# Kernel optimization log

Measured on AMD Instinct MI355X. Metric: run time of the kernel, lower is better.

Reference implementation:

```python
"""Two layers of a bidirectional hybrid encoder trunk (Griffin-style parallel gated branches).

Each layer: x += W_out( sum_b sigmoid(G_b h) * P_b(branch_b(h)) ),  h = RMSNorm(x)
  branch A: windowed grouped-query attention (+-128 tokens, banded 128-query blocks),
            per-head QK RMS-norm, learned per-head sink logit, shared T5 relative bias
  branch B: bidirectional gated linear attention (GLA), chunked, low-rank data-dependent
            decay per direction, per-head RMS-norm and swish output gate
  branch M: cross-attention (4 heads) into memory tokens, per-head QK RMS-norm
then x += SwiGLU(RMSNorm(x)).

Inputs:  x (BATCH, SEQ, D_MODEL) f32, mem (BATCH, N_MEM, D_MODEL) f32, parameters.
Output:  (BATCH, SEQ, D_MODEL).
"""
import math
import jax
import jax.numpy as jnp
from jax import lax
import numpy as np

D_MODEL = 1024
BATCH = 8
SEQ = 4096
DEPTH = 2

N_MEM = 256
H_A = 8
KVH_A = 2
G_A = H_A // KVH_A
DH_A = 64
WINDOW = 128
BLOCK = 128
KEY_SPAN = BLOCK + 2 * WINDOW
N_BUCKETS = 32
MAX_DISTANCE = 128
H_B = 4
DK_B = 64
DV_B = 128
GLA_RANK = 16
GLA_CHUNK = 64
GLA_NORMALIZER = 16.0
H_M = 4
DH_M = 128
BRANCH_W = 512
N_BRANCH = 3
D_FF = -(-8 * D_MODEL // (3 * 256)) * 256
EPS = 1e-6
NEG_INF = -1e30
IN_SIZES = (H_A * DH_A, KVH_A * DH_A, KVH_A * DH_A, H_B * DK_B, H_B * DK_B, H_B * DV_B, H_B * DV_B, 2 * GLA_RANK, H_M * DH_M, N_BRANCH * D_MODEL)
D_IN = sum(IN_SIZES)


def rmsnorm(x, g):
    xf = x.astype(jnp.float32)
    y = xf * lax.rsqrt(jnp.mean(xf * xf, axis=-1, keepdims=True) + EPS)
    return (y * g.astype(jnp.float32)).astype(x.dtype)


def t5_bucket(rel):
    nb = N_BUCKETS // 2
    max_exact = nb // 2
    ret = (rel > 0).astype(jnp.int32) * nb
    n = jnp.abs(rel)
    nf = jnp.maximum(n, 1).astype(jnp.float32)
    large = max_exact + (jnp.log(nf / max_exact) / math.log(MAX_DISTANCE / max_exact) * (nb - max_exact)).astype(jnp.int32)
    large = jnp.minimum(large, nb - 1)
    return ret + jnp.where(n < max_exact, n, large)


def window_attention(q, k, v, bias, sink):
    Bn, S = q.shape[0], q.shape[1]
    nblk = S // BLOCK
    pad = ((0, 0), (WINDOW, WINDOW), (0, 0), (0, 0))
    k_pad = jnp.pad(k, pad)
    v_pad = jnp.pad(v, pad)
    q_blocks = q.reshape(Bn, nblk, BLOCK, KVH_A, G_A, DH_A).swapaxes(0, 1)
    t = jnp.arange(BLOCK)[:, None]
    j = jnp.arange(KEY_SPAN)[None, :]
    in_band = jnp.abs(j - WINDOW - t) <= WINDOW
    scale = DH_A ** -0.5
    sink_f = sink.astype(jnp.float32)[:, :, None]

    def one_block(args):
        qb, i = args
        start = i * BLOCK
        kb = lax.dynamic_slice_in_dim(k_pad, start, KEY_SPAN, axis=1)
        vb = lax.dynamic_slice_in_dim(v_pad, start, KEY_SPAN, axis=1)
        kpos = start - WINDOW + jnp.arange(KEY_SPAN)
        valid = in_band & ((kpos >= 0) & (kpos < S))[None, :]
        s = jnp.einsum('bqhgd,bkhd->bhgqk', qb, kb).astype(jnp.float32) * scale + bias
        s = jnp.where(valid, s, NEG_INF)
        m = jnp.maximum(jnp.max(s, axis=-1), sink_f)
        p = jnp.exp(s - m[..., None])
        denom = jnp.sum(p, axis=-1) + jnp.exp(sink_f - m)
        o = jnp.einsum('bhgqk,bkhd->bqhgd', p.astype(v.dtype), vb)
        return o / denom.transpose(0, 3, 1, 2)[..., None].astype(o.dtype)

    out = lax.map(one_block, (q_blocks, jnp.arange(nblk)))
    return out.swapaxes(0, 1).reshape(Bn, S, H_A * DH_A)


def gla_chunked(q, k, v, log_a, strict):
    Bn, S, H, DK = q.shape
    DV = v.shape[-1]
    N = S // GLA_CHUNK

    def to_chunks(t):
        return t.astype(jnp.float32).reshape(Bn, N, GLA_CHUNK, H, t.shape[-1]).transpose(1, 0, 3, 2, 4)

    qc, kc, vc, gc = to_chunks(q), to_chunks(k), to_chunks(v), to_chunks(log_a)
    b = jnp.cumsum(gc, axis=3)
    b_last = b[:, :, :, -1:, :]
    qd = qc * jnp.exp(b)
    kd = kc * jnp.exp(-b)
    k_end = kc * jnp.exp(b_last - b)
    mask = jnp.tril(jnp.ones((GLA_CHUNK, GLA_CHUNK), dtype=bool), k=-1 if strict else 0)
    attn = jnp.where(mask, jnp.einsum('nbhcd,nbhsd->nbhcs', qd, kd), 0.0)
    o_intra = jnp.einsum('nbhcs,nbhse->nbhce', attn, vc)
    u = jnp.einsum('nbhsd,nbhse->nbhde', k_end, vc)
    decay = jnp.exp(b_last[:, :, :, 0, :])

    def step(state, inp):
        d, u_n = inp
        return state * d[..., None] + u_n, state

    _, s_prev = lax.scan(step, jnp.zeros((Bn, H, DK, DV), jnp.float32), (decay, u))
    o_inter = jnp.einsum('nbhcd,nbhde->nbhce', qd, s_prev)
    o = (o_intra + o_inter).transpose(1, 0, 3, 2, 4).reshape(Bn, S, H, DV)
    return o.astype(v.dtype)


def gla_branch(q, k, v, og, lr, w_up, b_dec, g_norm):
    Bn, S = q.shape[0], q.shape[1]
    q = q.reshape(Bn, S, H_B, DK_B) * (DK_B ** -0.5)
    k = k.reshape(Bn, S, H_B, DK_B)
    v = v.reshape(Bn, S, H_B, DV_B)
    logits = jnp.einsum('bsjr,jrk->bsjk', lr.reshape(Bn, S, 2, GLA_RANK).astype(jnp.float32), w_up.astype(jnp.float32)) + b_dec.astype(jnp.float32)
    la = (jax.nn.log_sigmoid(logits) / GLA_NORMALIZER).reshape(Bn, S, 2, H_B, DK_B)
    o_fwd = gla_chunked(q, k, v, la[:, :, 0], strict=False)
    flip = lambda t: jnp.flip(t, axis=1)
    o_bwd = flip(gla_chunked(flip(q), flip(k), flip(v), flip(la[:, :, 1]), strict=True))
    o = rmsnorm(o_fwd + o_bwd, g_norm).reshape(Bn, S, H_B * DV_B)
    return o * jax.nn.silu(og)


def memory_attention(q, k, v):
    Bn, S = q.shape[0], q.shape[1]
    s = jnp.einsum('bshd,bmhd->bhsm', q, k).astype(jnp.float32) * (DH_M ** -0.5)
    p = jax.nn.softmax(s, axis=-1).astype(v.dtype)
    return jnp.einsum('bhsm,bmhd->bshd', p, v).reshape(Bn, S, H_M * DH_M)


def setup_inputs(seed: int = 0) -> dict:
    key = jax.random.key(seed)
    ks = jax.random.split(key, 20)
    f32 = jnp.float32

    def nrm(k, shape, scale):
        return jax.random.normal(k, shape, f32) * scale

    def gain(k, shape):
        return 1.0 + 0.02 * jax.random.normal(k, shape, f32)

    return {
        'x': nrm(ks[0], (BATCH, SEQ, D_MODEL), 1.0),
        'mem': nrm(ks[1], (BATCH, N_MEM, D_MODEL), 1.0),
        'rel_bias': nrm(ks[2], (N_BUCKETS, H_A), 0.5),
        'norm_mix_g': gain(ks[3], (DEPTH, D_MODEL)),
        'norm_ffn_g': gain(ks[4], (DEPTH, D_MODEL)),
        'norm_mem_g': gain(ks[5], (DEPTH, D_MODEL)),
        'w_in': nrm(ks[6], (DEPTH, D_MODEL, D_IN), D_MODEL ** -0.5),
        'q_norm_a': gain(ks[7], (DEPTH, DH_A)),
        'k_norm_a': gain(ks[8], (DEPTH, DH_A)),
        'sink_a': nrm(ks[9], (DEPTH, H_A), 0.5),
        'w_decay_up': nrm(ks[10], (DEPTH, 2, GLA_RANK, H_B * DK_B), GLA_RANK ** -0.5),
        'b_decay': nrm(ks[11], (DEPTH, 2, H_B * DK_B), 0.1),
        'gla_norm_g': gain(ks[12], (DEPTH, DV_B)),
        'w_mem_kv': nrm(ks[13], (DEPTH, D_MODEL, 2 * H_M * DH_M), D_MODEL ** -0.5),
        'q_norm_m': gain(ks[14], (DEPTH, DH_M)),
        'k_norm_m': gain(ks[15], (DEPTH, DH_M)),
        'w_branch': nrm(ks[16], (DEPTH, N_BRANCH, BRANCH_W, D_MODEL), BRANCH_W ** -0.5),
        'w_out': nrm(ks[17], (DEPTH, D_MODEL, D_MODEL), 0.5 * D_MODEL ** -0.5),
        'w_ffn_in': nrm(ks[18], (DEPTH, D_MODEL, 2 * D_FF), D_MODEL ** -0.5),
        'w_ffn_out': nrm(ks[19], (DEPTH, D_FF, D_MODEL), 0.5 * D_FF ** -0.5),
    }


def reference(x, mem, rel_bias, norm_mix_g, norm_ffn_g, norm_mem_g, w_in, q_norm_a, k_norm_a, sink_a, w_decay_up, b_decay, gla_norm_g, w_mem_kv, q_norm_m, k_norm_m, w_branch, w_out, w_ffn_in, w_ffn_out):
    Bn, S, _ = x.shape
    n_mem = mem.shape[1]
    t = jnp.arange(BLOCK)[:, None]
    j = jnp.arange(KEY_SPAN)[None, :]
    rel = j - WINDOW - t
    band_bias = rel_bias[t5_bucket(rel)].astype(jnp.float32)
    band_bias = band_bias.transpose(2, 0, 1).reshape(KVH_A, G_A, BLOCK, KEY_SPAN)
    split_at = np.cumsum(IN_SIZES)[:-1].tolist()

    for l in range(DEPTH):
        h = rmsnorm(x, norm_mix_g[l])
        proj = h @ w_in[l]
        qa, ka, va, qb, kb, vb, gb, lr, qm, gl = jnp.split(proj, split_at, axis=-1)

        qa = rmsnorm(qa.reshape(Bn, S, KVH_A, G_A, DH_A), q_norm_a[l])
        ka = rmsnorm(ka.reshape(Bn, S, KVH_A, DH_A), k_norm_a[l])
        va = va.reshape(Bn, S, KVH_A, DH_A)
        o_a = window_attention(qa, ka, va, band_bias, sink_a[l].reshape(KVH_A, G_A))

        o_b = gla_branch(qb, kb, vb, gb, lr, w_decay_up[l], b_decay[l], gla_norm_g[l])

        mn = rmsnorm(mem, norm_mem_g[l])
        km, vm = jnp.split(mn @ w_mem_kv[l], 2, axis=-1)
        qm = rmsnorm(qm.reshape(Bn, S, H_M, DH_M), q_norm_m[l])
        km = rmsnorm(km.reshape(Bn, n_mem, H_M, DH_M), k_norm_m[l])
        o_m = memory_attention(qm, km, vm.reshape(Bn, n_mem, H_M, DH_M))

        branches = jnp.stack([o_a, o_b, o_m], axis=2)
        gates = jax.nn.sigmoid(gl.reshape(Bn, S, N_BRANCH, D_MODEL))
        merged = jnp.sum(gates * jnp.einsum('bsjc,jcd->bsjd', branches, w_branch[l]), axis=2)
        x = x + merged @ w_out[l]

        h2 = rmsnorm(x, norm_ffn_g[l])
        gate, up = jnp.split(h2 @ w_ffn_in[l], 2, axis=-1)
        x = x + (jax.nn.silu(gate) * up) @ w_ffn_out[l]
    return x
```

## Files before the change

### kernel.hip

```cpp
#include <hip/hip_runtime.h>
#include <cstdio>
#include <cstdint>

#ifndef MK_N_LAUNCHES
#define MK_N_LAUNCHES 1
#endif

#define LAS __attribute__((address_space(3)))
#define GAS __attribute__((address_space(1)))
typedef unsigned short bf16_t;
typedef short bf16x8 __attribute__((ext_vector_type(8)));
typedef short s16x4 __attribute__((ext_vector_type(4)));
typedef short v4i16_t __attribute__((ext_vector_type(4)));
typedef float f32x2 __attribute__((ext_vector_type(2)));
typedef float f32x4 __attribute__((ext_vector_type(4)));
typedef float f32x16 __attribute__((ext_vector_type(16)));
typedef unsigned u32x2 __attribute__((ext_vector_type(2)));
typedef unsigned u32x4 __attribute__((ext_vector_type(4)));
typedef __bf16 bf16x2_t __attribute__((ext_vector_type(2)));

constexpr int DM = 1024, BATCH = 8, SEQ = 4096, T = BATCH * SEQ, NMEM = 256, TMEM = BATCH * NMEM;
constexpr int DFF = 2816, DIN = 5920;
constexpr float EPS = 1e-6f, LOG2E = 1.4426950408889634f;
constexpr int NPH = 17;

constexpr size_t MiB = 1u << 20;
constexpr size_t WS_CTL = 0;
constexpr size_t WS_SS = 512 * 1024;
constexpr size_t WS_MSS = 1 * MiB;
constexpr size_t WS_BIAS = 1 * MiB + 64 * 1024;
constexpr size_t WS_PAR = 1 * MiB + 128 * 1024;
constexpr int PAR_GKA = 0, PAR_SINK = 64, PAR_GKM = 128, PAR_GLAG = 256, PAR_BDEC = 384, PAR_WDU = 896, PAR_LAYER = 896 + 8192;
constexpr size_t WS_DEC = 2 * MiB;
constexpr size_t WS_KVM = 3 * MiB;
constexpr size_t WS_MB = 11 * MiB;
constexpr size_t WS_W = 16 * MiB;
constexpr size_t W_INA = 0, W_ING = 6 * MiB, W_MKV = 12 * MiB, W_BR = 14 * MiB, W_OUT = 17 * MiB, W_FI = 19 * MiB, W_FO = 30 * MiB, W_LAYER = 35 * MiB + 512 * 1024;
constexpr size_t WS_XB = 88 * MiB;
constexpr size_t WS_QA = 152 * MiB;
constexpr size_t WS_OB = 184 * MiB;
constexpr size_t WS_QM = 216 * MiB;
constexpr size_t WS_KA = 248 * MiB, WS_VA = 256 * MiB;
constexpr size_t WS_QB = 264 * MiB, WS_KB = 280 * MiB;
constexpr size_t WS_VB = 296 * MiB, WS_OG = 328 * MiB;
constexpr size_t WS_LR = 360 * MiB;
constexpr size_t WS_QD = 362 * MiB;
constexpr size_t WS_U = 394 * MiB;
constexpr size_t WS_OI = 458 * MiB;
constexpr size_t WS_OT = 264 * MiB;
constexpr size_t WS_G = 248 * MiB;
constexpr size_t WS_MG = 440 * MiB;
constexpr size_t WS_H = 248 * MiB;
constexpr size_t WS_END = 512 * MiB;
static_assert(WS_OI + 32 * MiB <= WS_END && WS_MG + 64 * MiB <= WS_END && WS_W + 2 * W_LAYER <= WS_XB && WS_G + 192 * MiB <= WS_MG && WS_H + 176 * MiB <= WS_END, "ws map");

constexpr int CW_BAR = 4096;

constexpr int RING_BYTES = 131072;
constexpr int MISC_OFF = RING_BYTES;
constexpr int WSF_OFF = RING_BYTES + 1024;
constexpr int LDS_BYTES = 147456;

__device__ __forceinline__ unsigned cvtpk(float lo, float hi) { f32x2 v = {lo, hi}; bf16x2_t b = __builtin_convertvector(v, bf16x2_t); return __builtin_bit_cast(unsigned, b); }
__device__ __forceinline__ float bflo(unsigned w) { return __uint_as_float(w << 16); }
__device__ __forceinline__ float bfhi(unsigned w) { return __uint_as_float(w & 0xffff0000u); }
__device__ __forceinline__ float ex2(float x) { return __builtin_amdgcn_exp2f(x); }
__device__ __forceinline__ float sigmoidf_(float x) { return __builtin_amdgcn_rcpf(1.0f + ex2(-x * LOG2E)); }
__device__ __forceinline__ float siluf_(float x) { return x * sigmoidf_(x); }
__device__ __forceinline__ int crow(int r, int hi) { return (r & 3) + 8 * (r >> 2) + 4 * hi; }
__device__ __forceinline__ float swapmax(float v) { auto rr = __builtin_amdgcn_permlane32_swap(__float_as_uint(v), __float_as_uint(v), false, false); return fmaxf(__uint_as_float(rr[0]), __uint_as_float(rr[1])); }
__device__ __forceinline__ float swapsum(float v) { auto rr = __builtin_amdgcn_permlane32_swap(__float_as_uint(v), __float_as_uint(v), false, false); return __uint_as_float(rr[0]) + __uint_as_float(rr[1]); }
__device__ __forceinline__ s16x4 vtr(const LAS char* p) { return __builtin_bit_cast(s16x4, __builtin_amdgcn_ds_read_tr16_b64_v4i16((LAS v4i16_t*)p)); }
#define MFMA32(a, b, c) __builtin_amdgcn_mfma_f32_32x32x16_bf16((a), (b), (c), 0, 0, 0)
__device__ __forceinline__ bf16x8 pack8(const f32x16& x, int s) {
    u32x4 p; p.x = cvtpk(x[8 * s], x[8 * s + 1]); p.y = cvtpk(x[8 * s + 2], x[8 * s + 3]); p.z = cvtpk(x[8 * s + 4], x[8 * s + 5]); p.w = cvtpk(x[8 * s + 6], x[8 * s + 7]);
    return __builtin_bit_cast(bf16x8, p);
}
__device__ __forceinline__ bf16x8 mk8(s16x4 lo, s16x4 hi) { return (bf16x8){lo[0], lo[1], lo[2], lo[3], hi[0], hi[1], hi[2], hi[3]}; }

__device__ __forceinline__ int opaque_v(int v) { asm volatile("" : "+v"(v)); return v; }
namespace pg8 {
constexpr int BM = 256, BK = 64, HALF = 128, HTB = HALF * BK * 2, NXCD = 8, WGM = 8;
__host__ __device__ __forceinline__ int lds_byte(int r, int c) { const int st = (r >> 4) * 2 + (c >> 5), rr = r & 15, cc = c & 31, ob = rr * 64 + cc * 2; return st * 1024 + (ob ^ (((ob >> 9) & 1) << 5)); }
__host__ __device__ __forceinline__ void stage_rc(int b, int& R, int& C) { const int st = b / 1024, sb = b % 1024, swz = sb ^ (((sb >> 9) & 1) << 5); R = (st >> 1) * 16 + swz / 64; C = (st & 1) * 32 + (swz % 64) / 2; }
__host__ __device__ __forceinline__ int perm32(int rho) { const int n = rho >> 4, i = rho & 15; return 8 * (i >> 2) + 4 * n + (i & 3); }

struct Unit { int pm, pn, sub; unsigned aoff, boff; };
struct Gemm { const bf16_t* A; const bf16_t* Bt; int lda, ldb, K; };

struct Sched {
    int nM, nN, nSub, nwg, G, c; unsigned a_pm, a_sub, b_pn, b_sub;
    __device__ void init(int M, int N, int nSub_, int G_, int c_, unsigned a_pm_, unsigned a_sub_, unsigned b_pn_, unsigned b_sub_) {
        nM = M / BM; nN = N / BM; nSub = nSub_; nwg = nM * nN; G = G_; c = c_; a_pm = a_pm_; a_sub = a_sub_; b_pn = b_pn_; b_sub = b_sub_; }
    __device__ bool next(int i, Unit& u) const {
        const int round = i / nSub, sub = i - round * nSub;
        const long L = (long)round * G + c; if (L >= nwg) return false;
        int wgid = (int)L; { const int q = nwg / NXCD, r = nwg % NXCD, xcd = wgid % NXCD, off = wgid / NXCD; wgid = (xcd < r ? xcd * (q + 1) : r * (q + 1) + (xcd - r) * q) + off; }
        const int nig = WGM * nN, gid = wgid / nig, fm = gid * WGM, gsz = (nM - fm) < WGM ? (nM - fm) : WGM;
        u.pm = fm + ((wgid % nig) % gsz); u.pn = (wgid % nig) / gsz; u.sub = sub;
        u.aoff = (unsigned)u.pm * a_pm + (unsigned)sub * a_sub; u.boff = (unsigned)u.pn * b_pn + (unsigned)sub * b_sub; return true;
    }
};

template <class Epi, bool ALIGN_EPI, bool SP2>
__device__ __forceinline__ void gemm_phase(LAS unsigned char* lds, const Gemm g, const Sched& S, const Epi& E) {
    const int tid = opaque_v(threadIdx.x), wid = __builtin_amdgcn_readfirstlane(tid >> 6), lane = tid & 63, wr = wid >> 2, wc = wid & 3, fr = lane & 15, fq = lane >> 4;
    const int K = g.K, nt = K / BK;
    unsigned voffA[2], voffB[2];
#pragma unroll
    for (int i = 0; i < 2; ++i) { int R, C; stage_rc(tid * 16 + i * 8192, R, C); const int Rb = (R & ~31) + perm32(R & 31);
        voffA[i] = (unsigned)(R * g.lda + C) * 2u; voffB[i] = (unsigned)(Rb * g.ldb + C) * 2u; }
    const size_t kstep = (size_t)(BK * 2);
    const size_t hstepA = (size_t)HALF * g.lda * 2, hstepB = (size_t)HALF * g.ldb * 2;
    const unsigned ldsw = (unsigned)wid * 1024u;
    const int aoff = lds_byte(wr * 64 + fr, fq * 8), boff = lds_byte(wc * 32 + fr, fq * 8);
#define PG8_SA(b, h) (((b) * 2 + (h)) * HTB)
#define PG8_SB(b, h) ((4 + (b) * 2 + (h)) * HTB)
#define PG8_STAGE(bufoff, gbase, voff) do { _Pragma("unroll") for (int _i = 0; _i < 2; ++_i) \
        __builtin_amdgcn_global_load_lds((const unsigned*)((const char*)(gbase) + (voff)[_i]), (LAS unsigned*)(lds + (bufoff) + ldsw + _i * 8192), 16, 0, 0); } while (0)
#define PG8_LDA(dst, b, h) do { _Pragma("unroll") for (int m = 0; m < 4; ++m) _Pragma("unroll") for (int k = 0; k < 2; ++k) dst[m][k] = *(const LAS bf16x8*)(lds + PG8_SA(b, h) + aoff + m * 2048 + k * 1024); } while (0)
#define PG8_LDB(dst, b, h) do { _Pragma("unroll") for (int n = 0; n < 2; ++n) _Pragma("unroll") for (int k = 0; k < 2; ++k) dst[n][k] = *(const LAS bf16x8*)(lds + PG8_SB(b, h) + boff + n * 2048 + k * 1024); } while (0)
#define PG8_MMA(ai, bj, At, Bt) do { __builtin_amdgcn_s_setprio(1); _Pragma("unroll") for (int m = 0; m < 4; ++m) _Pragma("unroll") for (int n = 0; n < 2; ++n) _Pragma("unroll") for (int k = 0; k < 2; ++k) \
        acc[ai][bj][m][n] = __builtin_amdgcn_mfma_f32_16x16x32_bf16(Bt[n][k], At[m][k], acc[ai][bj][m][n], 0, 0, 0); __builtin_amdgcn_s_setprio(0); } while (0)
#define PG8_WAIT_V(n) asm volatile("s_waitcnt vmcnt(" #n ")" ::: "memory")
#define PG8_WAIT_L(n) asm volatile("s_waitcnt lgkmcnt(" #n ")" ::: "memory")
#define PG8_BAR __builtin_amdgcn_s_barrier()
#define PG8_SCHED __builtin_amdgcn_sched_barrier(0)
    Unit cur, nxt; int ui = 0;
    if (!S.next(0, cur)) return;
    f32x4 acc[2][2][4][2];
#pragma unroll
    for (int a = 0; a < 2; ++a)
#pragma unroll
        for (int b = 0; b < 2; ++b)
#pragma unroll
            for (int m = 0; m < 4; ++m)
#pragma unroll
                for (int n = 0; n < 2; ++n) acc[a][b][m][n] = (f32x4){0.f, 0.f, 0.f, 0.f};
    bf16x8 At[4][2], B0[2][2], B1[2][2];
    const char* cA = (const char*)g.A + cur.aoff; const char* cB = (const char*)g.Bt + cur.boff;
    if constexpr (SP2) {
        PG8_STAGE(PG8_SB(0, 0), cB, voffB); PG8_STAGE(PG8_SB(0, 1), cB + hstepB, voffB); PG8_STAGE(PG8_SA(0, 0), cA, voffA); PG8_STAGE(PG8_SA(0, 1), cA + hstepA, voffA);
        if (wr == 1) PG8_BAR;
        PG8_WAIT_V(2); PG8_BAR;
        PG8_STAGE(PG8_SB(1, 0), cB + kstep, voffB); PG8_STAGE(PG8_SA(1, 0), cA + kstep, voffA); PG8_STAGE(PG8_SB(1, 1), cB + hstepB + kstep, voffB);
        PG8_WAIT_V(6); PG8_BAR;
    } else {
        PG8_STAGE(PG8_SB(0, 0), cB, voffB); PG8_STAGE(PG8_SA(0, 0), cA, voffA); PG8_STAGE(PG8_SB(0, 1), cB + hstepB, voffB); PG8_STAGE(PG8_SA(0, 1), cA + hstepA, voffA);
        if (wr == 1) PG8_BAR;
        PG8_WAIT_V(4); PG8_BAR;
        PG8_STAGE(PG8_SB(1, 0), cB + kstep, voffB); PG8_STAGE(PG8_SA(1, 0), cA + kstep, voffA); PG8_STAGE(PG8_SB(1, 1), cB + hstepB + kstep, voffB);
        PG8_WAIT_V(6); PG8_BAR;
    }
    for (;;) {
        const bool has_next = S.next(ui + 1, nxt);
        const char* nA = has_next ? (const char*)g.A + nxt.aoff : cA; const char* nB = has_next ? (const char*)g.Bt + nxt.boff : cB;
        for (int t = 0; t < nt; t += 2) {
            const bool last = (t == nt - 2);
            const char* a1 = cA + (size_t)(t + 1) * kstep;
            const char* a2 = last ? nA : cA + (size_t)(t + 2) * kstep; const char* b2 = last ? nB : cB + (size_t)(t + 2) * kstep;
            const char* a3 = a2 + kstep; const char* b3 = b2 + kstep;
            if constexpr (SP2) {
            PG8_LDB(B0, 0, 0); PG8_LDB(B1, 0, 1); PG8_SCHED; PG8_LDA(At, 0, 0); PG8_STAGE(PG8_SA(1, 1), a1 + hstepA, voffA);
            PG8_WAIT_V(8); PG8_WAIT_L(0); PG8_BAR; PG8_MMA(0, 0, At, B0); PG8_MMA(0, 1, At, B1); PG8_BAR; PG8_SCHED;
            PG8_LDA(At, 0, 1); PG8_STAGE(PG8_SB(0, 0), b2, voffB); PG8_STAGE(PG8_SB(0, 1), b2 + hstepB, voffB); PG8_STAGE(PG8_SA(0, 0), a2, voffA);
            PG8_WAIT_V(8); PG8_WAIT_L(0); PG8_BAR; PG8_MMA(1, 0, At, B0); PG8_MMA(1, 1, At, B1); PG8_BAR; PG8_SCHED;
            PG8_LDB(B0, 1, 0); PG8_LDB(B1, 1, 1); PG8_SCHED; PG8_LDA(At, 1, 0); PG8_STAGE(PG8_SA(0, 1), a2 + hstepA, voffA);
            PG8_WAIT_V(8); PG8_WAIT_L(0); PG8_BAR; PG8_MMA(0, 0, At, B0); PG8_MMA(0, 1, At, B1); PG8_BAR; PG8_SCHED;
            PG8_LDA(At, 1, 1); PG8_STAGE(PG8_SB(1, 0), b3, voffB); PG8_STAGE(PG8_SB(1, 1), b3 + hstepB, voffB); PG8_STAGE(PG8_SA(1, 0), a3, voffA);
            PG8_WAIT_V(8); PG8_WAIT_L(0); PG8_BAR; PG8_MMA(1, 0, At, B0); PG8_MMA(1, 1, At, B1); PG8_BAR; PG8_SCHED;
            } else {
            PG8_LDB(B0, 0, 0); PG8_SCHED; PG8_LDA(At, 0, 0); PG8_STAGE(PG8_SA(1, 1), a1 + hstepA, voffA);
            PG8_WAIT_L(8); PG8_BAR; PG8_WAIT_L(0); PG8_MMA(0, 0, At, B0); PG8_BAR; PG8_SCHED;
            PG8_LDB(B1, 0, 1); PG8_STAGE(PG8_SB(0, 0), b2, voffB);
            PG8_BAR; PG8_WAIT_L(0); PG8_MMA(0, 1, At, B1); PG8_BAR;
            PG8_LDA(At, 0, 1); PG8_STAGE(PG8_SA(0, 0), a2, voffA);
            PG8_BAR; PG8_WAIT_L(0); PG8_MMA(1, 0, At, B0); PG8_BAR; PG8_SCHED;
            PG8_STAGE(PG8_SB(0, 1), b2 + hstepB, voffB);
            PG8_WAIT_V(6); PG8_BAR; PG8_MMA(1, 1, At, B1); PG8_BAR;
            PG8_LDB(B0, 1, 0); PG8_SCHED; PG8_LDA(At, 1, 0); PG8_STAGE(PG8_SA(0, 1), a2 + hstepA, voffA);
            PG8_WAIT_L(8); PG8_BAR; PG8_WAIT_L(0); PG8_MMA(0, 0, At, B0); PG8_BAR; PG8_SCHED;
            PG8_LDB(B1, 1, 1); PG8_STAGE(PG8_SB(1, 0), b3, voffB);
            PG8_BAR; PG8_WAIT_L(0); PG8_MMA(0, 1, At, B1); PG8_BAR;
            PG8_LDA(At, 1, 1); PG8_STAGE(PG8_SA(1, 0), a3, voffA);
            PG8_BAR; PG8_WAIT_L(0); PG8_MMA(1, 0, At, B0); PG8_BAR; PG8_SCHED;
            PG8_STAGE(PG8_SB(1, 1), b3 + hstepB, voffB);
            PG8_WAIT_V(6); PG8_BAR; PG8_MMA(1, 1, At, B1); PG8_BAR;
            }
        }
        if constexpr (ALIGN_EPI) { if (wr == 0) PG8_BAR; }
        const bool keep = E(acc, cur, wr, wc, fr, fq);
        if (!has_next) break;
        if (!keep) {
#pragma unroll
        for (int a = 0; a < 2; ++a)
#pragma unroll
            for (int b = 0; b < 2; ++b)
#pragma unroll
                for (int m = 0; m < 4; ++m)
#pragma unroll
                    for (int n = 0; n < 2; ++n) acc[a][b][m][n] = (f32x4){0.f, 0.f, 0.f, 0.f};
        }
        cur = nxt; cA = nA; cB = nB; ++ui;
        if constexpr (ALIGN_EPI) { if (wr == 1) PG8_BAR; }
    }
    PG8_WAIT_V(0);
    if constexpr (!ALIGN_EPI) { if (wr == 0) PG8_BAR; }
    PG8_BAR;
#undef PG8_SA
#undef PG8_SB
#undef PG8_STAGE
#undef PG8_LDA
#undef PG8_LDB
#undef PG8_MMA
#undef PG8_WAIT_V
#undef PG8_WAIT_L
#undef PG8_BAR
#undef PG8_SCHED
}
}
typedef f32x4 Acc[2][2][4][2];
using pg8::Unit;

__device__ __forceinline__ void st8(bf16_t* p, const f32x4 a, const f32x4 b) { u32x4 w; w.x = cvtpk(a[0], a[1]); w.y = cvtpk(a[2], a[3]); w.z = cvtpk(b[0], b[1]); w.w = cvtpk(b[2], b[3]); *(u32x4*)p = w; }

struct EpiQKV {
    unsigned char* ws; const float* ss; const float* gka;
    __device__ __forceinline__ bool operator()(Acc& acc, const Unit& u, int wr, int wc, int fr, int fq) const {
        const int G = 4 * u.pn + wc;
        if (G >= 45) return false;
        unsigned dmib; int ld, g0, op;
        if (G < 8) { dmib = WS_QA / MiB; ld = 512; g0 = 0; op = 1; }
        else if (G < 10) { dmib = WS_KA / MiB; ld = 128; g0 = 8; op = 2; }
        else if (G < 12) { dmib = WS_VA / MiB; ld = 128; g0 = 10; op = 0; }
        else if (G < 16) { dmib = WS_QB / MiB; ld = 256; g0 = 12; op = 3; }
        else if (G < 20) { dmib = WS_KB / MiB; ld = 256; g0 = 16; op = 0; }
        else if (G < 28) { dmib = WS_VB / MiB; ld = 512; g0 = 20; op = 0; }
        else if (G < 36) { dmib = WS_OG / MiB; ld = 512; g0 = 28; op = 4; }
        else if (G < 44) { dmib = WS_QM / MiB; ld = 512; g0 = 36; op = 0; }
        else { dmib = WS_LR / MiB; ld = 32; g0 = 44; op = 5; }
        bf16_t* base = (bf16_t*)(ws + (size_t)dmib * MiB); const int col = 64 * (G - g0);
        f32x4 gk[2][2];
#pragma unroll
        for (int bj = 0; bj < 2; ++bj)
#pragma unroll
            for (int n = 0; n < 2; ++n) {
                gk[bj][n] = (f32x4){1.f, 1.f, 1.f, 1.f};
                if (op == 2) { const int d = 32 * bj + 8 * fq + 4 * n; gk[bj][n] = *(const f32x4*)(gka + d); }
            }
        const int row0 = u.pm * 256 + wr * 64 + fr;
#pragma unroll
        for (int ai = 0; ai < 2; ++ai)
#pragma unroll
            for (int m = 0; m < 4; ++m) {
                const int row = row0 + ai * 128 + m * 16;
                const float rs = __builtin_amdgcn_rsqf(ss[row] * (1.0f / DM) + EPS);
                f32x4 v[2][2];
#pragma unroll
                for (int bj = 0; bj < 2; ++bj)
#pragma unroll
                    for (int n = 0; n < 2; ++n) v[bj][n] = acc[ai][bj][m][n] * rs;
                if (op == 1 || op == 2) {
                    float s = 0.f;
#pragma unroll
                    for (int bj = 0; bj < 2; ++bj)
#pragma unroll
                        for (int n = 0; n < 2; ++n) { const f32x4 x = v[bj][n]; s += (x[0] * x[0] + x[1] * x[1]) + (x[2] * x[2] + x[3] * x[3]); }
                    s += __shfl_xor(s, 16); s += __shfl_xor(s, 32);
                    const float r2 = __builtin_amdgcn_rsqf(s * (1.0f / 64.0f) + EPS);
#pragma unroll
                    for (int bj = 0; bj < 2; ++bj)
#pragma unroll
                        for (int n = 0; n < 2; ++n) v[bj][n] = v[bj][n] * r2 * gk[bj][n];
                } else if (op == 3) {
#pragma unroll
                    for (int bj = 0; bj < 2; ++bj)
#pragma unroll
                        for (int n = 0; n < 2; ++n) v[bj][n] = v[bj][n] * 0.125f;
                } else if (op == 4) {
#pragma unroll
                    for (int bj = 0; bj < 2; ++bj)
#pragma unroll
                        for (int n = 0; n < 2; ++n)
#pragma unroll
                            for (int e = 0; e < 4; ++e) v[bj][n][e] = siluf_(v[bj][n][e]);
                }
                bf16_t* rp = base + (size_t)row * ld + col + 8 * fq;
                st8(rp, v[0][0], v[0][1]);
                if (op != 5) st8(rp + 32, v[1][0], v[1][1]);
            }
        return false;
    }
};
template <int ACT> struct EpiRowScale {
    bf16_t* O; int ldc; size_t sub_stride; const float* ss;
    __device__ __forceinline__ bool operator()(Acc& acc, const Unit& u, int wr, int wc, int fr, int fq) const {
        const int row0 = u.pm * 256 + wr * 64 + fr, col0 = u.pn * 256 + wc * 32 + 8 * fq;
        bf16_t* base = O + (size_t)u.sub * sub_stride;
#pragma unroll
        for (int ai = 0; ai < 2; ++ai)
#pragma unroll
            for (int m = 0; m < 4; ++m) {
                const int row = row0 + ai * 128 + m * 16;
                const float rs = __builtin_amdgcn_rsqf(ss[row] * (1.0f / DM) + EPS);
#pragma unroll
                for (int bj = 0; bj < 2; ++bj) {
                    f32x4 a = acc[ai][bj][m][0] * rs, b = acc[ai][bj][m][1] * rs;
                    if (ACT == 1) {
#pragma unroll
                        for (int e = 0; e < 4; ++e) { a[e] = sigmoidf_(a[e]); b[e] = sigmoidf_(b[e]); }
                    }
                    st8(base + (size_t)row * ldc + col0 + bj * 128, a, b);
                }
            }
        return false;
    }
};
struct EpiMerge {
    const bf16_t* GT; bf16_t* O;
    __device__ __forceinline__ bool operator()(Acc& acc, const Unit& u, int wr, int wc, int fr, int fq) const {
        const int row0 = u.pm * 256 + wr * 64 + fr, col0 = u.pn * 256 + wc * 32 + 8 * fq;
        const int sub = u.sub;
#pragma unroll
        for (int ai = 0; ai < 2; ++ai)
#pragma unroll
            for (int m = 0; m < 4; ++m) {
                const int row = row0 + ai * 128 + m * 16;
#pragma unroll
                for (int bj = 0; bj < 2; ++bj) {
                    const bf16_t* gp = GT + (size_t)row * 3072 + sub * 1024 + col0 + bj * 128;
                    const u32x4 ga = *(const u32x4*)gp;
                    float f[8] = {bflo(ga.x), bfhi(ga.x), bflo(ga.y), bfhi(ga.y), bflo(ga.z), bfhi(ga.z), bflo(ga.w), bfhi(ga.w)};
                    if (sub < 2) {
                        const u32x4 gb = *(const u32x4*)(gp + 1024);
                        const float d[8] = {bflo(gb.x), bfhi(gb.x), bflo(gb.y), bfhi(gb.y), bflo(gb.z), bfhi(gb.z), bflo(gb.w), bfhi(gb.w)};
#pragma unroll
                        for (int e = 0; e < 8; ++e) f[e] = f[e] * __builtin_amdgcn_rcpf(fmaxf(d[e], 1e-30f));
                    }
                    f32x4 a = acc[ai][bj][m][0], b = acc[ai][bj][m][1];
#pragma unroll
                    for (int e = 0; e < 4; ++e) { a[e] *= f[e]; b[e] *= f[4 + e]; }
                    acc[ai][bj][m][0] = a; acc[ai][bj][m][1] = b;
                    if (sub == 2) st8(O + (size_t)row * DM + col0 + bj * 128, a, b);
                }
            }
        return sub < 2;
    }
};
struct EpiRes {
    const float* xin; float* xout; bf16_t* XB; float* ss;
    __device__ __forceinline__ bool operator()(Acc& acc, const Unit& u, int wr, int wc, int fr, int fq) const {
        const int row0 = u.pm * 256 + wr * 64 + fr, col0 = u.pn * 256 + wc * 32 + 8 * fq;
#pragma unroll
        for (int ai = 0; ai < 2; ++ai)
#pragma unroll
            for (int m = 0; m < 4; ++m) {
                const int row = row0 + ai * 128 + m * 16; float s = 0.f;
#pragma unroll
                for (int bj = 0; bj < 2; ++bj) {
                    const size_t off = (size_t)row * DM + col0 + bj * 128;
                    const f32x4 a = *(const f32x4*)(xin + off) + acc[ai][bj][m][0], b = *(const f32x4*)(xin + off + 4) + acc[ai][bj][m][1];
                    *(f32x4*)(xout + off) = a; *(f32x4*)(xout + off + 4) = b;
                    if (XB) { st8(XB + off, a, b); s += (a[0] * a[0] + a[1] * a[1]) + (a[2] * a[2] + a[3] * a[3]) + (b[0] * b[0] + b[1] * b[1]) + (b[2] * b[2] + b[3] * b[3]); }
                }
                if (XB) { s += __shfl_xor(s, 16); s += __shfl_xor(s, 32); if (fq == 0) atomicAdd(ss + row, s); }
            }
        return false;
    }
};
struct EpiFFN {
    bf16_t* H; const float* ss;
    __device__ __forceinline__ bool operator()(Acc& acc, const Unit& u, int wr, int wc, int fr, int fq) const {
        const int row0 = u.pm * 256 + wr * 64 + fr, col0 = u.pn * 128 + wc * 32 + 8 * fq;
#pragma unroll
        for (int ai = 0; ai < 2; ++ai)
#pragma unroll
            for (int m = 0; m < 4; ++m) {
                const int row = row0 + ai * 128 + m * 16;
                const float rs = __builtin_amdgcn_rsqf(ss[row] * (1.0f / DM) + EPS);
                f32x4 h[2];
#pragma unroll
                for (int n = 0; n < 2; ++n)
#pragma unroll
                    for (int e = 0; e < 4; ++e) { const float gt = acc[ai][0][m][n][e] * rs, up = acc[ai][1][m][n][e] * rs; h[n][e] = siluf_(gt) * up; }
                st8(H + (size_t)row * DFF + col0, h[0], h[1]);
            }
        return false;
    }
};

typedef GAS unsigned gu32;
#define XB_TMO      128
#define XB_XCNT(j)  (256  + 64 * (j))
#define XB_XSUB(j)  (1280 + 64 * (j))
#define XB_XGEN(j)  (2304 + 64 * (j))
#define XB_TOP      3328
#define XB_TOPGEN   3392
#define XCD_BAR_WORDS 3456
#define XB_SPIN_CAP (1u << 22)
__device__ __forceinline__ unsigned xb_ld(unsigned* p)              { return __hip_atomic_load(p, __ATOMIC_RELAXED, __HIP_MEMORY_SCOPE_AGENT); }
__device__ __forceinline__ unsigned xb_add(unsigned* p, unsigned v) { return __hip_atomic_fetch_add(p, v, __ATOMIC_RELAXED, __HIP_MEMORY_SCOPE_AGENT); }
__device__ __forceinline__ unsigned xb_xcc_id() { return (unsigned)__builtin_amdgcn_s_getreg((3 << 11) | 20) & 0xFu; }
#define XB_SPIN(cond, bar) do { unsigned _sp = 0; while (cond) { __builtin_amdgcn_s_sleep(1); \
    if ((++_sp & 255u) == 0u) { if (xb_ld(&(bar)[XB_TMO])) break; if (_sp > XB_SPIN_CAP) { atomicAdd(&(bar)[XB_TMO], 1u); break; } } } } while (0)
struct XcdBarrier { unsigned* bar; unsigned x; volatile LAS unsigned* st; };
__device__ __forceinline__ XcdBarrier xcd_barrier_post(unsigned* bar, volatile LAS unsigned* st) {
    XcdBarrier b; b.bar = bar; b.x = xb_xcc_id(); b.st = st;
    if (threadIdx.x == 0) (void)xb_add(&bar[XB_XCNT(b.x)], 1u);
    return b;
}
__device__ __forceinline__ void xcd_barrier_complete(unsigned* bar, unsigned x, unsigned& nloc, unsigned& nx) {
    const unsigned G = gridDim.x * gridDim.y * gridDim.z;
    unsigned sum, cnt, mine, sp = 0u;
    for (;;) {
        sum = 0u; cnt = 0u; mine = 0u;
#pragma unroll
        for (unsigned j = 0; j < 16; ++j) { const unsigned c = xb_ld(&bar[XB_XCNT(j)]); sum += c; cnt += (c > 0u) ? 1u : 0u; mine = (j == x) ? c : mine; }
        if (sum == G) break;
        __builtin_amdgcn_s_sleep(1);
        if ((++sp & 255u) == 0u) { if (xb_ld(&bar[XB_TMO])) break; if (sp > XB_SPIN_CAP) { atomicAdd(&bar[XB_TMO], 1u); break; } }
    }
    nloc = mine > 0u ? mine : 1u; nx = cnt > 0u ? cnt : 1u;
}
__device__ __forceinline__ void xcd_barrier(const XcdBarrier& b) {
    asm volatile("s_waitcnt vmcnt(0)" ::: "memory");
    __syncthreads();
    if (threadIdx.x == 0) {
        unsigned* bar = b.bar;
        __builtin_amdgcn_s_waitcnt(0);
        unsigned nloc = b.st[0], nx = b.st[1];
        if (nloc == 0u) { xcd_barrier_complete(bar, b.x, nloc, nx); b.st[0] = nloc; b.st[1] = nx; }
        const unsigned old = xb_add(&bar[XB_XSUB(b.x)], 1u);
        const unsigned gen = old / nloc;
        if (old + 1u == (gen + 1u) * nloc) {
            __builtin_amdgcn_fence(__ATOMIC_RELEASE, "agent");
            asm volatile("s_waitcnt vmcnt(0)" ::: "memory");
            const unsigned og = xb_add(&bar[XB_TOP], 1u);
            const unsigned tg = og / nx;
            if (og + 1u == (tg + 1u) * nx) xb_add(&bar[XB_TOPGEN], 1u);
            else XB_SPIN(xb_ld(&bar[XB_TOPGEN]) == tg, bar);
            __builtin_amdgcn_fence(__ATOMIC_ACQUIRE, "agent");
            xb_add(&bar[XB_XGEN(b.x)], 1u);
            asm volatile("s_waitcnt vmcnt(0)" ::: "memory");
        } else {
            XB_SPIN(xb_ld(&bar[XB_XGEN(b.x)]) == gen, bar);
            __builtin_amdgcn_fence(__ATOMIC_ACQUIRE, "agent");
            asm volatile("s_waitcnt vmcnt(0)" ::: "memory");
        }
    }
    __syncthreads();
}

struct Args { const float* in[20]; float* out; unsigned char* ws; int ph_lo, ph_hi; };
struct Frame {
    LAS unsigned char* lds; unsigned char* ws; int tid, lane, wave, G, bid;
    float* out;
};
__device__ __forceinline__ const float* par(const Frame& F, int l, int off) { return (const float*)(F.ws + WS_PAR) + l * PAR_LAYER + off; }
enum { I_X = 0, I_MEM, I_RELB, I_NMIX, I_NFFN, I_NMEM, I_WIN, I_QNA, I_KNA, I_SINK, I_WDU, I_BDEC, I_GLAG, I_WMKV, I_QNM, I_KNM, I_WBR, I_WOUT, I_WFI, I_WFO };

__device__ __forceinline__ float wave_sum(float v) {
#pragma unroll
    for (int o = 1; o < 64; o <<= 1) v += __shfl_xor(v, o);
    return v;
}

__device__ __forceinline__ void tr_item(const float* W, int ldw, int s0, int k0, bf16_t* Bt, int ldb, int n0, int kd0, const float* gain, LAS float* scr, int lane) {
#pragma unroll 8
    for (int i = 0; i < 32; ++i) { const int kk = 2 * i + (lane >> 5); float v = 0.f; if (s0 >= 0) { v = W[(size_t)(k0 + kk) * ldw + s0 + (lane & 31)]; if (gain) v *= gain[k0 + kk]; } scr[kk * 33 + (lane & 31)] = v; }
    asm volatile("s_waitcnt lgkmcnt(0)" ::: "memory");
    const int c = lane & 7;
#pragma unroll
    for (int j = 0; j < 4; ++j) { const int n = (lane >> 3) + 8 * j; const LAS float* s = scr + (8 * c) * 33 + n;
        u32x4 o; o.x = cvtpk(s[0 * 33], s[1 * 33]); o.y = cvtpk(s[2 * 33], s[3 * 33]); o.z = cvtpk(s[4 * 33], s[5 * 33]); o.w = cvtpk(s[6 * 33], s[7 * 33]);
        *(u32x4*)(Bt + (size_t)(n0 + n) * ldb + kd0 + k0 + 8 * c) = o; }
    asm volatile("s_waitcnt lgkmcnt(0)" ::: "memory");
}
__device__ __forceinline__ int ina_src(int n0) {
    const int pn = n0 >> 8, c = n0 & 255, bj = c >> 7, wc = (c >> 5) & 3;
    const int x = 64 * (4 * pn + wc) + 32 * bj;
    if (x < 2304) return x;
    if (x < 2816) return x + 32;
    if (x < 2848) return 2304 + (x - 2816);
    return -1;
}
__device__ __forceinline__ void p0_prologue(Frame& F, const Args& A) {
    LAS float* scr = (LAS float*)(F.lds + F.wave * 16384);
    const int gw = F.bid * 8 + F.wave, NGW = F.G * 8;
    constexpr int I_A = 96 * 16, I_G = 96 * 16, I_M = 32 * 16, I_B = 3 * 32 * 8, I_O = 32 * 16, I_FI = 176 * 16, I_FO = 32 * 44;
    constexpr int I_LAYER = I_A + I_G + I_M + I_B + I_O + I_FI + I_FO;
    for (int it = gw; it < 2 * I_LAYER; it += NGW) {
        const int l = it / I_LAYER; int r = it - l * I_LAYER;
        unsigned char* wl = F.ws + WS_W + (size_t)l * W_LAYER;
        if (r < I_A) { const int nb = r >> 4, kb = r & 15; tr_item(A.in[I_WIN] + (size_t)l * DM * DIN, DIN, ina_src(32 * nb), 64 * kb, (bf16_t*)(wl + W_INA), DM, 32 * nb, 0, A.in[I_NMIX] + l * DM, scr, F.lane); continue; } r -= I_A;
        if (r < I_G) { const int nb = r >> 4, kb = r & 15; tr_item(A.in[I_WIN] + (size_t)l * DM * DIN, DIN, 2848 + 32 * nb, 64 * kb, (bf16_t*)(wl + W_ING), DM, 32 * nb, 0, A.in[I_NMIX] + l * DM, scr, F.lane); continue; } r -= I_G;
        if (r < I_M) { const int nb = r >> 4, kb = r & 15; tr_item(A.in[I_WMKV] + (size_t)l * DM * 1024, 1024, 32 * nb, 64 * kb, (bf16_t*)(wl + W_MKV), DM, 32 * nb, 0, A.in[I_NMEM] + l * DM, scr, F.lane); continue; } r -= I_M;
        if (r < I_B) { const int j = r / 256, q = r % 256, nb = q >> 3, kb = q & 7; tr_item(A.in[I_WBR] + ((size_t)l * 3 + j) * 512 * DM, DM, 32 * nb, 64 * kb, (bf16_t*)(wl + W_BR), 1536, 32 * nb, 512 * j, nullptr, scr, F.lane); continue; } r -= I_B;
        if (r < I_O) { const int nb = r >> 4, kb = r & 15; tr_item(A.in[I_WOUT] + (size_t)l * DM * DM, DM, 32 * nb, 64 * kb, (bf16_t*)(wl + W_OUT), DM, 32 * nb, 0, nullptr, scr, F.lane); continue; } r -= I_O;
        if (r < I_FI) { const int nb = r >> 4, kb = r & 15, n0 = 32 * nb; const int src = 2816 * ((n0 >> 7) & 1) + 128 * (n0 >> 8) + (n0 & 127);
            tr_item(A.in[I_WFI] + (size_t)l * DM * 2 * DFF, 2 * DFF, src, 64 * kb, (bf16_t*)(wl + W_FI), DM, n0, 0, A.in[I_NFFN] + l * DM, scr, F.lane); continue; } r -= I_FI;
        { const int nb = r / 44, kb = r % 44; tr_item(A.in[I_WFO] + (size_t)l * DFF * DM, DM, 32 * nb, 64 * kb, (bf16_t*)(wl + W_FO), DFF, 32 * nb, 0, nullptr, scr, F.lane); }
    }
    for (int m = gw; m < T + TMEM; m += NGW) {
        const bool ism = m >= T; const int r = ism ? m - T : m;
        const f32x4* xr = (const f32x4*)((ism ? A.in[I_MEM] : A.in[I_X]) + (size_t)r * DM) + F.lane;
        bf16_t* orow = (bf16_t*)(F.ws + (ism ? WS_MB : WS_XB)) + (size_t)r * DM;
        f32x4* xo = (f32x4*)(F.out + (size_t)r * DM) + F.lane;
        float s = 0.f;
#pragma unroll
        for (int j = 0; j < 4; ++j) { const f32x4 v = xr[64 * j]; if (!ism) xo[64 * j] = v; s += (v.x * v.x + v.y * v.y) + (v.z * v.z + v.w * v.w);
            u32x2 w; w.x = cvtpk(v.x, v.y); w.y = cvtpk(v.z, v.w); *(u32x2*)(orow + 256 * j + 4 * F.lane) = w; }
        s = wave_sum(s);
        if (F.lane == 0) ((float*)(F.ws + (ism ? WS_MSS : WS_SS)))[r] = s;
    }
    if (F.bid == 1) {
        for (int i = F.tid; i < 2 * PAR_LAYER; i += 512) {
            const int l = i / PAR_LAYER, o = i % PAR_LAYER; float v = 0.f;
            if (o < 64) v = A.in[I_QNA][l * 64 + o] * A.in[I_KNA][l * 64 + o] * (0.125f * LOG2E);
            else if (o < 72) v = A.in[I_SINK][l * 8 + (o - 64)] * LOG2E;
            else if (o < 128) v = 0.f;
            else if (o < 256) v = A.in[I_QNM][l * 128 + (o - 128)] * A.in[I_KNM][l * 128 + (o - 128)] * (0.08838834764831845f * LOG2E);
            else if (o < 384) v = A.in[I_GLAG][l * 128 + (o - 256)];
            else if (o < 896) v = A.in[I_BDEC][l * 512 + (o - 384)];
            else v = A.in[I_WDU][l * 8192 + (o - 896)];
            ((float*)(F.ws + WS_PAR))[i] = v;
        }
    }
    if (F.bid == 0) {
        for (int i = F.tid; i < 8 * 257; i += 512) {
            const int h = i / 257, rel = i % 257 - 128, n = rel < 0 ? -rel : rel;
            int bk = n < 8 ? n : (2 + (31 - __builtin_clz((unsigned)(n * n)))); if (bk > 15) bk = 15;
            if (rel > 0) bk += 16;
            ((float*)(F.ws + WS_BIAS))[i] = A.in[I_RELB][bk * 8 + h] * LOG2E;
        }
    }
}

__device__ __forceinline__ void winattn_unit(Frame& F, int l, int unit) {
    const int b = unit >> 6, i = (unit >> 1) & 31, kvh = unit & 1;
    const int tid = F.tid, lane = F.lane, r32 = lane & 31, hi = lane >> 5, w = F.wave;
    const bf16_t* KA = (const bf16_t*)(F.ws + WS_KA); const bf16_t* VA = (const bf16_t*)(F.ws + WS_VA); bf16_t* QA = (bf16_t*)(F.ws + WS_QA);
    LAS unsigned char* Kt = F.lds; LAS unsigned char* Vt = F.lds + 49152; LAS float* bias = (LAS float*)(F.lds + 98304);
    LAS float* wsf = (LAS float*)(F.lds + WSF_OFF) + w * 64;
    const int start = 128 * i;
    for (int idx = tid; idx < 3072; idx += 512) {
        const int j = idx >> 3, ch = idx & 7, kpos = start - 128 + j;
        u32x4 kv = {0u, 0u, 0u, 0u}, vv = {0u, 0u, 0u, 0u};
        if (kpos >= 0 && kpos < SEQ) { const size_t off = (size_t)(b * SEQ + kpos) * 128 + kvh * 64 + ch * 8; kv = *(const u32x4*)(KA + off); vv = *(const u32x4*)(VA + off); }
        *(LAS u32x4*)(Kt + j * 128 + ((ch ^ ((j >> 1) & 7)) << 4)) = kv;
        *(LAS u32x4*)(Vt + ((ch >> 2) * 24 + (j >> 4)) * 1024 + (j & 15) * 64 + (ch & 3) * 16) = vv;
    }
    for (int idx = tid; idx < 4 * 257; idx += 512) bias[idx] = ((const float*)(F.ws + WS_BIAS))[(kvh * 4) * 257 + idx];
    __syncthreads();
    const int g = w >> 1, half = w & 1, h = kvh * 4 + g;
    const float sink2 = par(F, l, PAR_SINK)[h];
    const LAS float* bh = bias + g * 257;
    const int vlane = ((lane >> 4) & 1) * 32 + (lane & 3) * 8 + (4 * hi + ((lane & 15) >> 2)) * 64;
#pragma unroll 1
    for (int qq = 0; qq < 2; ++qq) {
        const int qb = 2 * half + qq, t = 32 * qb + r32;
        const size_t qrow = (size_t)(b * SEQ + start + t);
        bf16x8 qf[4];
#pragma unroll
        for (int ds = 0; ds < 4; ++ds) qf[ds] = *(const bf16x8*)(QA + qrow * 512 + h * 64 + 16 * ds + 8 * hi);
        float m = sink2, lsum = (hi == 0) ? 1.0f : 0.0f;
        f32x16 o[2]; o[0] = f32x16{}; o[1] = f32x16{};
#pragma unroll 1
        for (int kt = qb; kt <= qb + 8; ++kt) {
            const int kp0 = start - 128 + 32 * kt;
            if (kp0 + 31 < 0 || kp0 >= SEQ) continue;
            f32x16 s = f32x16{};
#pragma unroll
            for (int ds = 0; ds < 4; ++ds) {
                const int kr = 32 * kt + r32, ch = 2 * ds + hi;
                const bf16x8 kf = *(const LAS bf16x8*)(Kt + kr * 128 + ((ch ^ ((kr >> 1) & 7)) << 4));
                s = MFMA32(kf, qf[ds], s);
            }
            float rm = -1e30f;
#pragma unroll
            for (int r = 0; r < 16; ++r) {
                const int j = 32 * kt + crow(r, hi), rel = j - 128 - t, kpos = start - 128 + j;
                const bool ok = (rel >= -128) && (rel <= 128) && (kpos >= 0) && (kpos < SEQ);
                const int ridx = min(max(rel + 128, 0), 256);
                const float v = ok ? s[r] + bh[ridx] : -1e30f;
                s[r] = v; rm = fmaxf(rm, v);
            }
            rm = swapmax(rm);
            const float mn = fmaxf(m, rm), alpha = ex2(m - mn); m = mn;
            float ps = 0.f;
#pragma unroll
            for (int r = 0; r < 16; ++r) { const float p = ex2(s[r] - mn); s[r] = p; ps += p; }
            lsum = lsum * alpha + ps;
            if (!__all(alpha == 1.0f)) {
                if (hi == 0) wsf[r32] = alpha;
                asm volatile("s_waitcnt lgkmcnt(0)" ::: "memory");
#pragma unroll
                for (int r = 0; r < 16; ++r) { const float a = wsf[crow(r, hi)]; o[0][r] *= a; o[1][r] *= a; }
            }
            const bf16x8 p0 = pack8(s, 0), p1 = pack8(s, 1);
#pragma unroll
            for (int d0 = 0; d0 < 2; ++d0) {
                const LAS char* vb = (const LAS char*)Vt + (d0 * 24 + 2 * kt) * 1024 + vlane;
                const bf16x8 v0 = mk8(vtr(vb), vtr(vb + 512)), v1 = mk8(vtr(vb + 1024), vtr(vb + 1024 + 512));
                o[d0] = MFMA32(p0, v0, o[d0]); o[d0] = MFMA32(p1, v1, o[d0]);
            }
        }
        lsum = swapsum(lsum);
        if (hi == 0) wsf[32 + r32] = __builtin_amdgcn_rcpf(lsum);
        asm volatile("s_waitcnt lgkmcnt(0)" ::: "memory");
        bf16_t* Ob = QA + (size_t)(b * SEQ + start + 32 * qb) * 512 + h * 64 + r32;
#pragma unroll
        for (int r = 0; r < 16; ++r) { const float rl = wsf[32 + crow(r, hi)]; const int orow = crow(r, hi);
#pragma unroll
            for (int d0 = 0; d0 < 2; ++d0) Ob[(size_t)orow * 512 + 32 * d0] = (bf16_t)(cvtpk(o[d0][r] * rl, 0.f) & 0xffffu); }
    }
    __syncthreads();
}

__device__ __forceinline__ void memattn_unit(Frame& F, int l, int unit) {
    const int b = unit >> 5, h = (unit >> 3) & 3, rb = unit & 7;
    const int tid = F.tid, lane = F.lane, r32 = lane & 31, hi = lane >> 5, w = F.wave;
    const bf16_t* KV = (const bf16_t*)(F.ws + WS_KVM) + (size_t)l * TMEM * 1024; bf16_t* QM = (bf16_t*)(F.ws + WS_QM);
    LAS unsigned char* Kt = F.lds; LAS unsigned char* Vt = F.lds + 65536;
    LAS float* wsf = (LAS float*)(F.lds + WSF_OFF) + w * 64;
    const float* gkm = par(F, l, PAR_GKM);
    for (int idx = tid; idx < 4096; idx += 512) {
        const int j = idx >> 4, ch = idx & 15;
        const bf16_t* rp = KV + (size_t)(b * NMEM + j) * 1024 + h * 128 + ch * 8;
        const u32x4 kv = *(const u32x4*)rp, vv = *(const u32x4*)(rp + 512);
        float f[8] = {bflo(kv.x), bfhi(kv.x), bflo(kv.y), bfhi(kv.y), bflo(kv.z), bfhi(kv.z), bflo(kv.w), bfhi(kv.w)};
        float s = 0.f;
#pragma unroll
        for (int e = 0; e < 8; ++e) s += f[e] * f[e];
        s += __shfl_xor(s, 1); s += __shfl_xor(s, 2); s += __shfl_xor(s, 4); s += __shfl_xor(s, 8);
        const float rs = __builtin_amdgcn_rsqf(s * (1.0f / 128.0f) + EPS);
#pragma unroll
        for (int e = 0; e < 8; ++e) f[e] *= rs * gkm[ch * 8 + e];
        u32x4 ko; ko.x = cvtpk(f[0], f[1]); ko.y = cvtpk(f[2], f[3]); ko.z = cvtpk(f[4], f[5]); ko.w = cvtpk(f[6], f[7]);
        *(LAS u32x4*)(Kt + j * 256 + ((ch ^ (j & 15)) << 4)) = ko;
        *(LAS u32x4*)(Vt + ((ch >> 2) * 16 + (j >> 4)) * 1024 + (j & 15) * 64 + (ch & 3) * 16) = vv;
    }
    __syncthreads();
    const int vlane = ((lane >> 4) & 1) * 32 + (lane & 3) * 8 + (4 * hi + ((lane & 15) >> 2)) * 64;
#pragma unroll 1
    for (int qq = 0; qq < 2; ++qq) {
        const size_t q0 = (size_t)b * SEQ + rb * 512 + w * 64 + qq * 32;
        bf16x8 qf[8]; float qs = 0.f;
#pragma unroll
        for (int ds = 0; ds < 8; ++ds) { const u32x4 qv = *(const u32x4*)(QM + (q0 + r32) * 512 + h * 128 + 16 * ds + 8 * hi); qf[ds] = __builtin_bit_cast(bf16x8, qv);
            const float a0 = bflo(qv.x), a1 = bfhi(qv.x), a2 = bflo(qv.y), a3 = bfhi(qv.y), a4 = bflo(qv.z), a5 = bfhi(qv.z), a6 = bflo(qv.w), a7 = bfhi(qv.w);
            qs += (a0 * a0 + a1 * a1) + (a2 * a2 + a3 * a3) + (a4 * a4 + a5 * a5) + (a6 * a6 + a7 * a7); }
        qs = swapsum(qs);
        const float rq = __builtin_amdgcn_rsqf(qs * (1.0f / 128.0f) + EPS);
        float m = -1e30f, lsum = 0.f;
        f32x16 o[4]; o[0] = f32x16{}; o[1] = f32x16{}; o[2] = f32x16{}; o[3] = f32x16{};
#pragma unroll 1
        for (int kt = 0; kt < 8; ++kt) {
            f32x16 s = f32x16{};
#pragma unroll
            for (int ds = 0; ds < 8; ++ds) {
                const int kr = 32 * kt + r32, ch = 2 * ds + hi;
                const bf16x8 kf = *(const LAS bf16x8*)(Kt + kr * 256 + ((ch ^ (kr & 15)) << 4));
                s = MFMA32(kf, qf[ds], s);
            }
            float rm = -1e30f;
#pragma unroll
            for (int r = 0; r < 16; ++r) { s[r] *= rq; rm = fmaxf(rm, s[r]); }
            rm = swapmax(rm);
            const float mn = fmaxf(m, rm), alpha = ex2(m - mn); m = mn;
            float ps = 0.f;
#pragma unroll
            for (int r = 0; r < 16; ++r) { const float p = ex2(s[r] - mn); s[r] = p; ps += p; }
            lsum = lsum * alpha + ps;
            if (!__all(alpha == 1.0f)) {
                if (hi == 0) wsf[r32] = alpha;
                asm volatile("s_waitcnt lgkmcnt(0)" ::: "memory");
#pragma unroll
                for (int r = 0; r < 16; ++r) { const float a = wsf[crow(r, hi)]; o[0][r] *= a; o[1][r] *= a; o[2][r] *= a; o[3][r] *= a; }
            }
            const bf16x8 p0 = pack8(s, 0), p1 = pack8(s, 1);
#pragma unroll
            for (int d0 = 0; d0 < 4; ++d0) {
                const LAS char* vb = (const LAS char*)Vt + (d0 * 16 + 2 * kt) * 1024 + vlane;
                const bf16x8 v0 = mk8(vtr(vb), vtr(vb + 512)), v1 = mk8(vtr(vb + 1024), vtr(vb + 1024 + 512));
                o[d0] = MFMA32(p0, v0, o[d0]); o[d0] = MFMA32(p1, v1, o[d0]);
            }
        }
        lsum = swapsum(lsum);
        if (hi == 0) wsf[32 + r32] = __builtin_amdgcn_rcpf(lsum);
        asm volatile("s_waitcnt lgkmcnt(0)" ::: "memory");
        bf16_t* Ob = QM + q0 * 512 + h * 128 + r32;
#pragma unroll
        for (int r = 0; r < 16; ++r) { const float rl = wsf[32 + crow(r, hi)]; const int orow = crow(r, hi);
#pragma unroll
            for (int d0 = 0; d0 < 4; ++d0) Ob[(size_t)orow * 512 + 32 * d0] = (bf16_t)(cvtpk(o[d0][r] * rl, 0.f) & 0xffffu); }
    }
    __syncthreads();
}

__device__ __forceinline__ void st_tile(unsigned* p, const f32x16& x, int lane) {
#pragma unroll
    for (int i = 0; i < 8; ++i) p[i * 64 + lane] = cvtpk(x[2 * i], x[2 * i + 1]);
}
__device__ __forceinline__ void ld_tile_add(const unsigned* p, f32x16& x, int lane) {
#pragma unroll
    for (int i = 0; i < 8; ++i) { const unsigned w = p[i * 64 + lane]; x[2 * i] += bflo(w); x[2 * i + 1] += bfhi(w); }
}
__device__ __forceinline__ float wave_prefix(float v, int lane) {
#pragma unroll
    for (int o = 1; o < 64; o <<= 1) { const float t = __shfl_up(v, o); if (lane >= o) v += t; }
    return v;
}
__device__ __forceinline__ void gla_intra_unit(Frame& F, int l, int unit) {
    const int b = unit >> 8, n = (unit >> 2) & 63, h = unit & 3;
    const int tid = F.tid, lane = F.lane, r32 = lane & 31, hi = lane >> 5, w = F.wave;
    const size_t m0 = (size_t)b * SEQ + 64 * n;
    const bf16_t* QB = (const bf16_t*)(F.ws + WS_QB); const bf16_t* KB = (const bf16_t*)(F.ws + WS_KB); const bf16_t* VB = (const bf16_t*)(F.ws + WS_VB); const bf16_t* LR = (const bf16_t*)(F.ws + WS_LR);
    bf16_t* QD = (bf16_t*)(F.ws + WS_QD);
    LAS unsigned char* L = F.lds;
    for (int idx = tid; idx < 1024; idx += 512) { const int j = idx >> 4, ch = idx & 15;
        const u32x4 vv = *(const u32x4*)(VB + (m0 + j) * 512 + h * 128 + ch * 8);
        *(LAS u32x4*)(L + 49152 + ((ch >> 2) * 4 + (j >> 4)) * 1024 + (j & 15) * 64 + (ch & 3) * 16) = vv; }
    {
        const int c = lane;
        float lrf[32];
        { const u32x4* lp = (const u32x4*)(LR + (m0 + c) * 32);
#pragma unroll
          for (int q = 0; q < 4; ++q) { const u32x4 x = lp[q]; lrf[8 * q + 0] = bflo(x.x); lrf[8 * q + 1] = bfhi(x.x); lrf[8 * q + 2] = bflo(x.y); lrf[8 * q + 3] = bfhi(x.y); lrf[8 * q + 4] = bflo(x.z); lrf[8 * q + 5] = bfhi(x.z); lrf[8 * q + 6] = bflo(x.w); lrf[8 * q + 7] = bfhi(x.w); } }
        const u32x4 q8 = *(const u32x4*)(QB + (m0 + c) * 256 + h * 64 + 8 * w), k8 = *(const u32x4*)(KB + (m0 + c) * 256 + h * 64 + 8 * w);
        const float qv[8] = {bflo(q8.x), bfhi(q8.x), bflo(q8.y), bfhi(q8.y), bflo(q8.z), bfhi(q8.z), bflo(q8.w), bfhi(q8.w)};
        const float kv[8] = {bflo(k8.x), bfhi(k8.x), bflo(k8.y), bfhi(k8.y), bflo(k8.z), bfhi(k8.z), bflo(k8.w), bfhi(k8.w)};
        const float* wu = par(F, l, PAR_WDU); const float* bd = par(F, l, PAR_BDEC);
        float* DEC = (float*)(F.ws + WS_DEC) + (size_t)unit * 128;
#pragma unroll
        for (int dir = 0; dir < 2; ++dir) {
            float qd[8], kd[8], ke[8];
#pragma unroll
            for (int d = 0; d < 8; ++d) {
                const int dd = h * 64 + 8 * w + d;
                float lg = bd[dir * 256 + dd];
#pragma unroll
                for (int r = 0; r < 16; ++r) lg += lrf[dir * 16 + r] * wu[(dir * 16 + r) * 256 + dd];
                const float tt = ex2(-fabsf(lg) * LOG2E);
                const float la2 = (fminf(lg, 0.f) * LOG2E - __builtin_amdgcn_logf(1.0f + tt)) * (1.0f / 16.0f);
                const float pre = wave_prefix(la2, lane);
                const float tot = __shfl(pre, 63);
                const float bb = dir == 0 ? pre : (tot - pre + la2);
                const float e1 = ex2(bb), e2 = ex2(-bb), e3 = ex2(tot - bb);
                qd[d] = qv[d] * e1; kd[d] = kv[d] * e2; ke[d] = kv[d] * e3;
                if (lane == 0) DEC[dir * 64 + 8 * w + d] = ex2(tot);
            }
            u32x4 a, bq, cq;
            a.x = cvtpk(qd[0], qd[1]); a.y = cvtpk(qd[2], qd[3]); a.z = cvtpk(qd[4], qd[5]); a.w = cvtpk(qd[6], qd[7]);
            bq.x = cvtpk(kd[0], kd[1]); bq.y = cvtpk(kd[2], kd[3]); bq.z = cvtpk(kd[4], kd[5]); bq.w = cvtpk(kd[6], kd[7]);
            cq.x = cvtpk(ke[0], ke[1]); cq.y = cvtpk(ke[2], ke[3]); cq.z = cvtpk(ke[4], ke[5]); cq.w = cvtpk(ke[6], ke[7]);
            *(u32x4*)(QD + ((size_t)dir * T + m0 + c) * 256 + h * 64 + 8 * w) = a;
            const int kso = c * 128 + ((w ^ ((c >> 1) & 7)) << 4);
            *(LAS u32x4*)(L + dir * 16384 + kso) = a;
            *(LAS u32x4*)(L + dir * 16384 + 8192 + kso) = bq;
            *(LAS u32x4*)(L + 32768 + dir * 8192 + ((w >> 2) * 4 + (c >> 4)) * 1024 + (c & 15) * 64 + (w & 3) * 16) = cq;
        }
    }
    __syncthreads();
    const int vperm = ((lane >> 4) & 1) * 32 + (lane & 3) * 8 + (4 * hi + ((lane & 15) >> 2)) * 64;
    const int vnat = ((lane >> 4) & 1) * 32 + (lane & 3) * 8 + (8 * hi + ((lane & 15) >> 2)) * 64;
    {
        const int ct = w & 1, dvt = w >> 1;
        f32x16 o = f32x16{};
#pragma unroll
        for (int dir = 0; dir < 2; ++dir)
#pragma unroll
            for (int st = 0; st < 2; ++st) {
                if ((dir == 0 && st > ct) || (dir == 1 && st < ct)) continue;
                f32x16 x = f32x16{};
#pragma unroll
                for (int ds = 0; ds < 4; ++ds) {
                    const int sr = 32 * st + r32, cr = 32 * ct + r32, ch = 2 * ds + hi;
                    const bf16x8 kf = *(const LAS bf16x8*)(L + dir * 16384 + 8192 + sr * 128 + ((ch ^ ((sr >> 1) & 7)) << 4));
                    const bf16x8 qf = *(const LAS bf16x8*)(L + dir * 16384 + cr * 128 + ((ch ^ ((cr >> 1) & 7)) << 4));
                    x = MFMA32(kf, qf, x);
                }
                if (st == ct) {
#pragma unroll
                    for (int r = 0; r < 16; ++r) { const int s_ = crow(r, hi), c_ = r32; const bool keepv = dir == 0 ? (s_ <= c_) : (s_ > c_); if (!keepv) x[r] = 0.f; }
                }
                const bf16x8 p0 = pack8(x, 0), p1 = pack8(x, 1);
                const LAS char* vb = (const LAS char*)L + 49152 + (dvt * 4 + 2 * st) * 1024 + vperm;
                const bf16x8 v0 = mk8(vtr(vb), vtr(vb + 512)), v1 = mk8(vtr(vb + 1024), vtr(vb + 1024 + 512));
                o = MFMA32(p0, v0, o); o = MFMA32(p1, v1, o);
            }
        st_tile((unsigned*)(F.ws + WS_OI) + ((size_t)unit * 8 + ct * 4 + dvt) * 512, o, lane);
    }
    {
        const int dkt = w & 1, dvt = w >> 1;
#pragma unroll
        for (int dir = 0; dir < 2; ++dir) {
            f32x16 u = f32x16{};
#pragma unroll
            for (int t = 0; t < 4; ++t) {
                const LAS char* ka = (const LAS char*)L + 32768 + dir * 8192 + (dkt * 4 + t) * 1024 + vnat;
                const LAS char* vb = (const LAS char*)L + 49152 + (dvt * 4 + t) * 1024 + vnat;
                const bf16x8 af = mk8(vtr(ka), vtr(ka + 256)), bfr = mk8(vtr(vb), vtr(vb + 256));
                u = MFMA32(af, bfr, u);
            }
            st_tile((unsigned*)(F.ws + WS_U) + (((size_t)unit * 2 + dir) * 8 + dkt * 4 + dvt) * 512, u, lane);
        }
    }
    __syncthreads();
}
__device__ __forceinline__ void gla_scan(Frame& F, int chain) {
    const int b = chain >> 3, h = (chain >> 1) & 3, dir = chain & 1;
    const int lane = F.lane, r32 = lane & 31, hi = lane >> 5, dvt = F.wave;
    if (dvt >= 4) return;
    const bf16_t* QD = (const bf16_t*)(F.ws + WS_QD) + (size_t)dir * T * 256;
    f32x16 S0 = f32x16{}, S1 = f32x16{};
#pragma unroll 1
    for (int step = 0; step < 64; ++step) {
        const int n = dir == 0 ? step : 63 - step;
        const int unit = (b * 64 + n) * 4 + h;
        const size_t m0 = (size_t)b * SEQ + 64 * n;
        bf16x8 qa[2][4];
#pragma unroll
        for (int ct = 0; ct < 2; ++ct)
#pragma unroll
            for (int t = 0; t < 4; ++t) {
                const bf16_t* qp = QD + (m0 + 32 * ct + r32) * 256 + h * 64 + 16 * t + 4 * hi;
                const u32x2 lo = *(const u32x2*)qp, hh = *(const u32x2*)(qp + 8);
                u32x4 q4; q4.x = lo.x; q4.y = lo.y; q4.z = hh.x; q4.w = hh.y; qa[ct][t] = __builtin_bit_cast(bf16x8, q4);
            }
        const unsigned* up = (const unsigned*)(F.ws + WS_U) + (((size_t)unit * 2 + dir) * 8 + dvt) * 512;
        unsigned u0[8], u1[8];
#pragma unroll
        for (int i = 0; i < 8; ++i) { u0[i] = up[i * 64 + lane]; u1[i] = up[4 * 512 + i * 64 + lane]; }
        const float* dp = (const float*)(F.ws + WS_DEC) + (size_t)unit * 128 + dir * 64;
        f32x4 d0[4], d1[4];
#pragma unroll
        for (int q = 0; q < 4; ++q) { d0[q] = *(const f32x4*)(dp + 8 * q + 4 * hi); d1[q] = *(const f32x4*)(dp + 32 + 8 * q + 4 * hi); }
        const bf16x8 sb0 = pack8(S0, 0), sb1 = pack8(S0, 1), sb2 = pack8(S1, 0), sb3 = pack8(S1, 1);
        f32x16 oi[2];
#pragma unroll
        for (int ct = 0; ct < 2; ++ct) { f32x16 a = f32x16{}; a = MFMA32(qa[ct][0], sb0, a); a = MFMA32(qa[ct][1], sb1, a); a = MFMA32(qa[ct][2], sb2, a); a = MFMA32(qa[ct][3], sb3, a); oi[ct] = a; }
#pragma unroll
        for (int i = 0; i < 8; ++i) {
            S0[2 * i] = S0[2 * i] * d0[(2 * i) >> 2][(2 * i) & 3] + bflo(u0[i]); S0[2 * i + 1] = S0[2 * i + 1] * d0[(2 * i + 1) >> 2][(2 * i + 1) & 3] + bfhi(u0[i]);
            S1[2 * i] = S1[2 * i] * d1[(2 * i) >> 2][(2 * i) & 3] + bflo(u1[i]); S1[2 * i + 1] = S1[2 * i + 1] * d1[(2 * i + 1) >> 2][(2 * i + 1) & 3] + bfhi(u1[i]);
        }
        unsigned* op = (unsigned*)(F.ws + WS_OT) + (size_t)dir * (8 * MiB) + ((size_t)unit * 8 + dvt) * 512;
        st_tile(op, oi[0], lane); st_tile(op + 4 * 512, oi[1], lane);
    }
}
__device__ __forceinline__ void gla_final_unit(Frame& F, int l, int unit) {
    const int b = unit >> 8, n = (unit >> 2) & 63, h = unit & 3;
    const int tid = F.tid, lane = F.lane, r32 = lane & 31, hi = lane >> 5, w = F.wave;
    const size_t m0 = (size_t)b * SEQ + 64 * n;
    LAS float* Fz = (LAS float*)F.lds;
    {
        const int ct = w & 1, dvt = w >> 1;
        const size_t toff = ((size_t)unit * 8 + ct * 4 + dvt) * 512;
        f32x16 o = f32x16{};
        ld_tile_add((const unsigned*)(F.ws + WS_OI) + toff, o, lane);
        ld_tile_add((const unsigned*)(F.ws + WS_OT) + toff, o, lane);
        ld_tile_add((const unsigned*)(F.ws + WS_OT) + 8 * MiB + toff, o, lane);
#pragma unroll
        for (int r = 0; r < 16; ++r) Fz[(32 * ct + crow(r, hi)) * 132 + 32 * dvt + r32] = o[r];
    }
    __syncthreads();
    {
        const int row = tid >> 3, c0 = (tid & 7) * 16;
        f32x4 v[4]; float s = 0.f;
#pragma unroll
        for (int q = 0; q < 4; ++q) { v[q] = *(const LAS f32x4*)(Fz + row * 132 + c0 + 4 * q); s += (v[q].x * v[q].x + v[q].y * v[q].y) + (v[q].z * v[q].z + v[q].w * v[q].w); }
        s += __shfl_xor(s, 1); s += __shfl_xor(s, 2); s += __shfl_xor(s, 4);
        const float rs = __builtin_amdgcn_rsqf(s * (1.0f / 128.0f) + EPS);
        const float* gn = par(F, l, PAR_GLAG) + c0;
        const bf16_t* ogp = (const bf16_t*)(F.ws + WS_OG) + (m0 + row) * 512 + h * 128 + c0;
        const u32x4 g0 = *(const u32x4*)ogp, g1 = *(const u32x4*)(ogp + 8);
        const float og[16] = {bflo(g0.x), bfhi(g0.x), bflo(g0.y), bfhi(g0.y), bflo(g0.z), bfhi(g0.z), bflo(g0.w), bfhi(g0.w), bflo(g1.x), bfhi(g1.x), bflo(g1.y), bfhi(g1.y), bflo(g1.z), bfhi(g1.z), bflo(g1.w), bfhi(g1.w)};
        float r_[16];
#pragma unroll
        for (int q = 0; q < 4; ++q)
#pragma unroll
            for (int e = 0; e < 4; ++e) r_[4 * q + e] = v[q][e] * rs * gn[4 * q + e] * og[4 * q + e];
        bf16_t* op = (bf16_t*)(F.ws + WS_OB) + (m0 + row) * 512 + h * 128 + c0;
        u32x4 a, bq; a.x = cvtpk(r_[0], r_[1]); a.y = cvtpk(r_[2], r_[3]); a.z = cvtpk(r_[4], r_[5]); a.w = cvtpk(r_[6], r_[7]);
        bq.x = cvtpk(r_[8], r_[9]); bq.y = cvtpk(r_[10], r_[11]); bq.z = cvtpk(r_[12], r_[13]); bq.w = cvtpk(r_[14], r_[15]);
        *(u32x4*)op = a; *(u32x4*)(op + 8) = bq;
    }
    __syncthreads();
}

__global__ void __launch_bounds__(512, 2) fwd_kernel(Args args) {
    extern __shared__ __attribute__((aligned(16))) unsigned char lds_raw[];
    Frame F;
    F.lds = (LAS unsigned char*)lds_raw; F.ws = args.ws; F.tid = threadIdx.x; F.lane = F.tid & 63; F.wave = __builtin_amdgcn_readfirstlane(F.tid >> 6);
    F.G = gridDim.x; F.bid = blockIdx.x; F.out = args.out;
    volatile LAS unsigned* MISC = (volatile LAS unsigned*)(F.lds + MISC_OFF);
    if (F.tid < 32) MISC[F.tid] = 0u;
    __syncthreads();
    const int lo = args.ph_lo, hi_ = args.ph_hi;
    XcdBarrier bar; bar.bar = (unsigned*)(F.ws + WS_CTL) + CW_BAR; bar.x = 0; bar.st = nullptr;
    if (hi_ - lo > 1) bar = xcd_barrier_post((unsigned*)(F.ws + WS_CTL) + CW_BAR, MISC + 8);
#ifndef PH_MASK
#define PH_MASK 0x1ff
#endif
#define IN(k) (lo <= (k) && (k) < hi_)
#define PM(j) ((PH_MASK >> (j)) & 1)
#define FRESH() do { F.tid = opaque_v(threadIdx.x); F.lane = F.tid & 63; F.wave = __builtin_amdgcn_readfirstlane(F.tid >> 6); } while (0)
#define SEAM(k) do { if (IN(k) && IN((k) + 1)) xcd_barrier(bar); } while (0)
    float* SSb = (float*)(F.ws + WS_SS);

    if (PM(0) && IN(0)) { FRESH(); p0_prologue(F, args); }
    SEAM(0);
#pragma unroll 1
    for (int l = 0; l < 2; ++l) {
        const int pb = 1 + 8 * l;
        unsigned char* wl = F.ws + WS_W + (size_t)l * W_LAYER;
        if (PM(1) && IN(pb + 0)) {
            {
                pg8::Gemm g{(const bf16_t*)(F.ws + WS_XB), (const bf16_t*)(wl + W_INA), DM, DM, DM};
                pg8::Sched S; S.init(T, 3072, 1, F.G, F.bid, (size_t)256 * DM * 2, 0, (size_t)256 * DM * 2, 0);
                EpiQKV E{F.ws, SSb + (size_t)(2 * l) * T, par(F, l, PAR_GKA)};
                pg8::gemm_phase<EpiQKV, true, true>(F.lds, g, S, E);
            }
            if (l == 0) {
                pg8::Gemm g{(const bf16_t*)(F.ws + WS_MB), (const bf16_t*)(F.ws + WS_W + W_MKV), DM, DM, DM};
                pg8::Sched S; S.init(TMEM, 1024, 2, F.G, F.bid, (size_t)256 * DM * 2, 0, (size_t)256 * DM * 2, W_LAYER);
                EpiRowScale<0> E{(bf16_t*)(F.ws + WS_KVM), 1024, (size_t)TMEM * 1024, (const float*)(F.ws + WS_MSS)};
                pg8::gemm_phase<EpiRowScale<0>, true, true>(F.lds, g, S, E);
            }
        }
        SEAM(pb + 0);
        if (PM(2) && IN(pb + 1)) { FRESH(); for (int u = F.bid; u < 2048; u += F.G) gla_intra_unit(F, l, u); }
        SEAM(pb + 1);
        if (PM(3) && IN(pb + 2)) {
            FRESH();
            if (F.bid < 64) gla_scan(F, F.bid);
            else { const int nb = F.G - 64;
                for (int u = F.bid - 64; u < 512 + 256; u += nb) { if (u < 512) winattn_unit(F, l, u); else memattn_unit(F, l, u - 512); } }
        }
        SEAM(pb + 2);
        if (PM(4) && IN(pb + 3)) {
            FRESH();
            for (int u = F.bid; u < 2048; u += F.G) gla_final_unit(F, l, u);
            pg8::Gemm g{(const bf16_t*)(F.ws + WS_XB), (const bf16_t*)(wl + W_ING), DM, DM, DM};
            pg8::Sched S; S.init(T, 3072, 1, F.G, F.bid, (size_t)256 * DM * 2, 0, (size_t)256 * DM * 2, 0);
            EpiRowScale<1> E{(bf16_t*)(F.ws + WS_G), 3072, 0, SSb + (size_t)(2 * l) * T};
            pg8::gemm_phase<EpiRowScale<1>, true, true>(F.lds, g, S, E);
        }
        SEAM(pb + 3);
        if (PM(5) && IN(pb + 4)) {
            pg8::Gemm g{(const bf16_t*)(F.ws + WS_QA), (const bf16_t*)(wl + W_BR), 512, 1536, 512};
            pg8::Sched S; S.init(T, 1024, 3, F.G, F.bid, (size_t)256 * 512 * 2, 32 * MiB, (size_t)256 * 1536 * 2, 512 * 2);
            EpiMerge E{(const bf16_t*)(F.ws + WS_G), (bf16_t*)(F.ws + WS_MG)};
            pg8::gemm_phase<EpiMerge, true, true>(F.lds, g, S, E);
        }
        SEAM(pb + 4);
        if (PM(6) && IN(pb + 5)) {
            pg8::Gemm g{(const bf16_t*)(F.ws + WS_MG), (const bf16_t*)(wl + W_OUT), DM, DM, DM};
            pg8::Sched S; S.init(T, 1024, 1, F.G, F.bid, (size_t)256 * DM * 2, 0, (size_t)256 * DM * 2, 0);
            EpiRes E{F.out, F.out, (bf16_t*)(F.ws + WS_XB), SSb + (size_t)(2 * l + 1) * T};
            pg8::gemm_phase<EpiRes, true, true>(F.lds, g, S, E);
        }
        SEAM(pb + 5);
        if (PM(7) && IN(pb + 6)) {
            pg8::Gemm g{(const bf16_t*)(F.ws + WS_XB), (const bf16_t*)(wl + W_FI), DM, DM, DM};
            pg8::Sched S; S.init(T, 2 * DFF, 1, F.G, F.bid, (size_t)256 * DM * 2, 0, (size_t)256 * DM * 2, 0);
            EpiFFN E{(bf16_t*)(F.ws + WS_H), SSb + (size_t)(2 * l + 1) * T};
            pg8::gemm_phase<EpiFFN, true, true>(F.lds, g, S, E);
        }
        SEAM(pb + 6);
        if (PM(8) && IN(pb + 7)) {
            pg8::Gemm g{(const bf16_t*)(F.ws + WS_H), (const bf16_t*)(wl + W_FO), DFF, DFF, DFF};
            pg8::Sched S; S.init(T, 1024, 1, F.G, F.bid, (size_t)256 * DFF * 2, 0, (size_t)256 * DFF * 2, 0);
            EpiRes E{F.out, F.out, l == 0 ? (bf16_t*)(F.ws + WS_XB) : nullptr, SSb + (size_t)(2 * l + 2) * T};
            pg8::gemm_phase<EpiRes, true, true>(F.lds, g, S, E);
        }
        SEAM(pb + 7);
    }
#undef IN
#undef SEAM
}

extern "C" void kernel_launch(void* const* d_in, const int* in_sizes, int n_in, void* d_out, int out_size, void* d_ws, size_t ws_size, hipStream_t stream) {
    static int grid = 0;
    if (grid == 0) {
        if (n_in != 20 || ws_size < WS_END) { fprintf(stderr, "kernel_launch: unexpected n_in %d / ws %zu\n", n_in, ws_size); grid = -1; return; }
        int dev = 0, cus = 0, per_cu = 0;
        if (hipGetDevice(&dev) != hipSuccess || hipDeviceGetAttribute(&cus, hipDeviceAttributeMultiprocessorCount, dev) != hipSuccess) { grid = -1; return; }
        if (hipFuncSetAttribute((const void*)fwd_kernel, hipFuncAttributeMaxDynamicSharedMemorySize, LDS_BYTES) != hipSuccess) { fprintf(stderr, "kernel_launch: hipFuncSetAttribute failed\n"); grid = -1; return; }
        if (hipOccupancyMaxActiveBlocksPerMultiprocessor(&per_cu, (const void*)fwd_kernel, 512, LDS_BYTES) != hipSuccess || per_cu < 1) { fprintf(stderr, "kernel_launch: occupancy query says %d blocks/CU\n", per_cu); per_cu = 1; }
        (void)hipGetLastError();
        grid = cus;
    }
    if (grid < 0) return;
    (void)hipMemsetAsync((char*)d_ws + WS_CTL, 0, 1 * MiB, stream);
    Args a{};
    for (int i = 0; i < 20; ++i) a.in[i] = (const float*)d_in[i];
    a.out = (float*)d_out; a.ws = (unsigned char*)d_ws;
#if MK_N_LAUNCHES == 1
    a.ph_lo = 0; a.ph_hi = NPH;
    hipLaunchKernelGGL(fwd_kernel, dim3(grid), dim3(512), LDS_BYTES, stream, a);
#else
    for (int p = 0; p < NPH; ++p) { a.ph_lo = p; a.ph_hi = p + 1; hipLaunchKernelGGL(fwd_kernel, dim3(grid), dim3(512), LDS_BYTES, stream, a); }
#endif
}
```

Baseline: 3.581 ms.

## Restructure GLA intra/final phases, precompute padded window bias, add phase probe hooks

The GLA intra phase now prefetches the next unit's inputs into registers and stages the decay weights in LDS. Its output is stored in natural row layout so the final GLA pass becomes a flat streaming elementwise kernel. Window attention pads the relative-bias table so the per-score band masking and index clamping are dropped. Several __syncthreads are replaced with raw waitcnt+barrier. The x copy to the output in the prologue is removed by reading the input directly in the first residual. Phase-repeat probe macros with dry-run flags are also added; they are off by default. Risks include extra register pressure from prefetch and correctness of the padded bias at sequence edges.

```diff
diff --git a/kernel.hip b/kernel.hip
--- a/kernel.hip
+++ b/kernel.hip
@@ -6,6 +6,10 @@
 #define MK_N_LAUNCHES 1
 #endif
 
+#ifndef PROBE_PHASE
+#define PROBE_PHASE -1
+#define PROBE_REPS 0
+#endif
 #define LAS __attribute__((address_space(3)))
 #define GAS __attribute__((address_space(1)))
 typedef unsigned short bf16_t;
@@ -348,7 +352,7 @@
     }
 };
 struct EpiRes {
-    const float* xin; float* xout; bf16_t* XB; float* ss;
+    const float* xin; float* xout; bf16_t* XB; float* ss; bool dry;
     __device__ __forceinline__ bool operator()(Acc& acc, const Unit& u, int wr, int wc, int fr, int fq) const {
         const int row0 = u.pm * 256 + wr * 64 + fr, col0 = u.pn * 256 + wc * 32 + 8 * fq;
 #pragma unroll
@@ -360,10 +364,10 @@
                 for (int bj = 0; bj < 2; ++bj) {
                     const size_t off = (size_t)row * DM + col0 + bj * 128;
                     const f32x4 a = *(const f32x4*)(xin + off) + acc[ai][bj][m][0], b = *(const f32x4*)(xin + off + 4) + acc[ai][bj][m][1];
-                    *(f32x4*)(xout + off) = a; *(f32x4*)(xout + off + 4) = b;
-                    if (XB) { st8(XB + off, a, b); s += (a[0] * a[0] + a[1] * a[1]) + (a[2] * a[2] + a[3] * a[3]) + (b[0] * b[0] + b[1] * b[1]) + (b[2] * b[2] + b[3] * b[3]); }
+                    if (!dry) { *(f32x4*)(xout + off) = a; *(f32x4*)(xout + off + 4) = b; }
+                    if (XB && !dry) { st8(XB + off, a, b); s += (a[0] * a[0] + a[1] * a[1]) + (a[2] * a[2] + a[3] * a[3]) + (b[0] * b[0] + b[1] * b[1]) + (b[2] * b[2] + b[3] * b[3]); }
                 }
-                if (XB) { s += __shfl_xor(s, 16); s += __shfl_xor(s, 32); if (fq == 0) atomicAdd(ss + row, s); }
+                if (XB && !dry) { s += __shfl_xor(s, 16); s += __shfl_xor(s, 32); if (fq == 0) atomicAdd(ss + row, s); }
             }
         return false;
     }
@@ -466,7 +470,7 @@
 }
 
 __device__ __forceinline__ void tr_item(const float* W, int ldw, int s0, int k0, bf16_t* Bt, int ldb, int n0, int kd0, const float* gain, LAS float* scr, int lane) {
-#pragma unroll 8
+#pragma unroll
     for (int i = 0; i < 32; ++i) { const int kk = 2 * i + (lane >> 5); float v = 0.f; if (s0 >= 0) { v = W[(size_t)(k0 + kk) * ldw + s0 + (lane & 31)]; if (gain) v *= gain[k0 + kk]; } scr[kk * 33 + (lane & 31)] = v; }
     asm volatile("s_waitcnt lgkmcnt(0)" ::: "memory");
     const int c = lane & 7;
@@ -505,10 +509,9 @@
         const bool ism = m >= T; const int r = ism ? m - T : m;
         const f32x4* xr = (const f32x4*)((ism ? A.in[I_MEM] : A.in[I_X]) + (size_t)r * DM) + F.lane;
         bf16_t* orow = (bf16_t*)(F.ws + (ism ? WS_MB : WS_XB)) + (size_t)r * DM;
-        f32x4* xo = (f32x4*)(F.out + (size_t)r * DM) + F.lane;
         float s = 0.f;
 #pragma unroll
-        for (int j = 0; j < 4; ++j) { const f32x4 v = xr[64 * j]; if (!ism) xo[64 * j] = v; s += (v.x * v.x + v.y * v.y) + (v.z * v.z + v.w * v.w);
+        for (int j = 0; j < 4; ++j) { const f32x4 v = xr[64 * j]; s += (v.x * v.x + v.y * v.y) + (v.z * v.z + v.w * v.w);
             u32x2 w; w.x = cvtpk(v.x, v.y); w.y = cvtpk(v.z, v.w); *(u32x2*)(orow + 256 * j + 4 * F.lane) = w; }
         s = wave_sum(s);
         if (F.lane == 0) ((float*)(F.ws + (ism ? WS_MSS : WS_SS)))[r] = s;
@@ -536,7 +539,7 @@
     }
 }
 
-__device__ __forceinline__ void winattn_unit(Frame& F, int l, int unit) {
+__device__ __forceinline__ void winattn_unit(Frame& F, int l, int unit, bool dry) {
     const int b = unit >> 6, i = (unit >> 1) & 31, kvh = unit & 1;
     const int tid = F.tid, lane = F.lane, r32 = lane & 31, hi = lane >> 5, w = F.wave;
     const bf16_t* KA = (const bf16_t*)(F.ws + WS_KA); const bf16_t* VA = (const bf16_t*)(F.ws + WS_VA); bf16_t* QA = (bf16_t*)(F.ws + WS_QA);
@@ -550,11 +553,12 @@
         *(LAS u32x4*)(Kt + j * 128 + ((ch ^ ((j >> 1) & 7)) << 4)) = kv;
         *(LAS u32x4*)(Vt + ((ch >> 2) * 24 + (j >> 4)) * 1024 + (j & 15) * 64 + (ch & 3) * 16) = vv;
     }
-    for (int idx = tid; idx < 4 * 257; idx += 512) bias[idx] = ((const float*)(F.ws + WS_BIAS))[(kvh * 4) * 257 + idx];
-    __syncthreads();
+    for (int idx = tid; idx < 4 * 321; idx += 512) { const int g_ = idx / 321, rel = idx % 321 - 160;
+        bias[idx] = (rel >= -128 && rel <= 128) ? ((const float*)(F.ws + WS_BIAS))[(kvh * 4 + g_) * 257 + rel + 128] : -1e30f; }
+    asm volatile("s_waitcnt lgkmcnt(0)\n\ts_barrier" ::: "memory");
     const int g = w >> 1, half = w & 1, h = kvh * 4 + g;
     const float sink2 = par(F, l, PAR_SINK)[h];
-    const LAS float* bh = bias + g * 257;
+    const LAS float* bh = bias + g * 321;
     const int vlane = ((lane >> 4) & 1) * 32 + (lane & 3) * 8 + (4 * hi + ((lane & 15) >> 2)) * 64;
 #pragma unroll 1
     for (int qq = 0; qq < 2; ++qq) {
@@ -577,14 +581,9 @@
                 s = MFMA32(kf, qf[ds], s);
             }
             float rm = -1e30f;
-#pragma unroll
-            for (int r = 0; r < 16; ++r) {
-                const int j = 32 * kt + crow(r, hi), rel = j - 128 - t, kpos = start - 128 + j;
-                const bool ok = (rel >= -128) && (rel <= 128) && (kpos >= 0) && (kpos < SEQ);
-                const int ridx = min(max(rel + 128, 0), 256);
-                const float v = ok ? s[r] + bh[ridx] : -1e30f;
-                s[r] = v; rm = fmaxf(rm, v);
-            }
+            const LAS float* bt = bh + (32 * (kt - qb) + 32 - r32 + 4 * hi);
+#pragma unroll
+            for (int r = 0; r < 16; ++r) { const float v = s[r] + bt[(r & 3) + 8 * (r >> 2)]; s[r] = v; rm = fmaxf(rm, v); }
             rm = swapmax(rm);
             const float mn = fmaxf(m, rm), alpha = ex2(m - mn); m = mn;
             float ps = 0.f;
@@ -612,12 +611,12 @@
 #pragma unroll
         for (int r = 0; r < 16; ++r) { const float rl = wsf[32 + crow(r, hi)]; const int orow = crow(r, hi);
 #pragma unroll
-            for (int d0 = 0; d0 < 2; ++d0) Ob[(size_t)orow * 512 + 32 * d0] = (bf16_t)(cvtpk(o[d0][r] * rl, 0.f) & 0xffffu); }
-    }
-    __syncthreads();
-}
-
-__device__ __forceinline__ void memattn_unit(Frame& F, int l, int unit) {
+            for (int d0 = 0; d0 < 2; ++d0) { const bf16_t ov = (bf16_t)(cvtpk(o[d0][r] * rl, 0.f) & 0xffffu); if (!dry) Ob[(size_t)orow * 512 + 32 * d0] = ov; } }
+    }
+    asm volatile("s_waitcnt lgkmcnt(0)\n\ts_barrier" ::: "memory");
+}
+
+__device__ __forceinline__ void memattn_unit(Frame& F, int l, int unit, bool dry) {
     const int b = unit >> 5, h = (unit >> 3) & 3, rb = unit & 7;
     const int tid = F.tid, lane = F.lane, r32 = lane & 31, hi = lane >> 5, w = F.wave;
     const bf16_t* KV = (const bf16_t*)(F.ws + WS_KVM) + (size_t)l * TMEM * 1024; bf16_t* QM = (bf16_t*)(F.ws + WS_QM);
@@ -640,7 +639,7 @@
         *(LAS u32x4*)(Kt + j * 256 + ((ch ^ (j & 15)) << 4)) = ko;
         *(LAS u32x4*)(Vt + ((ch >> 2) * 16 + (j >> 4)) * 1024 + (j & 15) * 64 + (ch & 3) * 16) = vv;
     }
-    __syncthreads();
+    asm volatile("s_waitcnt lgkmcnt(0)\n\ts_barrier" ::: "memory");
     const int vlane = ((lane >> 4) & 1) * 32 + (lane & 3) * 8 + (4 * hi + ((lane & 15) >> 2)) * 64;
 #pragma unroll 1
     for (int qq = 0; qq < 2; ++qq) {
@@ -693,14 +692,18 @@
 #pragma unroll
         for (int r = 0; r < 16; ++r) { const float rl = wsf[32 + crow(r, hi)]; const int orow = crow(r, hi);
 #pragma unroll
-            for (int d0 = 0; d0 < 4; ++d0) Ob[(size_t)orow * 512 + 32 * d0] = (bf16_t)(cvtpk(o[d0][r] * rl, 0.f) & 0xffffu); }
-    }
-    __syncthreads();
+            for (int d0 = 0; d0 < 4; ++d0) { const bf16_t ov = (bf16_t)(cvtpk(o[d0][r] * rl, 0.f) & 0xffffu); if (!dry) Ob[(size_t)orow * 512 + 32 * d0] = ov; } }
+    }
+    asm volatile("s_waitcnt lgkmcnt(0)\n\ts_barrier" ::: "memory");
 }
 
 __device__ __forceinline__ void st_tile(unsigned* p, const f32x16& x, int lane) {
 #pragma unroll
     for (int i = 0; i < 8; ++i) p[i * 64 + lane] = cvtpk(x[2 * i], x[2 * i + 1]);
+}
+__device__ __forceinline__ void st_nat(bf16_t* p, const f32x16& x, int r32, int hi) {
+#pragma unroll
+    for (int r = 0; r < 16; ++r) p[(size_t)crow(r, hi) * 512 + r32] = (bf16_t)(cvtpk(x[r], 0.f) & 0xffffu);
 }
 __device__ __forceinline__ void ld_tile_add(const unsigned* p, f32x16& x, int lane) {
 #pragma unroll
@@ -711,45 +714,60 @@
     for (int o = 1; o < 64; o <<= 1) { const float t = __shfl_up(v, o); if (lane >= o) v += t; }
     return v;
 }
-__device__ __forceinline__ void gla_intra_unit(Frame& F, int l, int unit) {
+struct IntraPre { u32x4 lr[4]; u32x4 q8, k8, v0, v1; };
+__device__ __forceinline__ void gla_intra_load(const Frame& F, int unit, IntraPre& P) {
+    const int b = unit >> 8, n = (unit >> 2) & 63, h = unit & 3, c = F.lane, w = F.wave;
+    const size_t m0 = (size_t)b * SEQ + 64 * n;
+    const u32x4* lp = (const u32x4*)((const bf16_t*)(F.ws + WS_LR) + (m0 + c) * 32);
+#pragma unroll
+    for (int q = 0; q < 4; ++q) P.lr[q] = lp[q];
+    P.q8 = *(const u32x4*)((const bf16_t*)(F.ws + WS_QB) + (m0 + c) * 256 + h * 64 + 8 * w);
+    P.k8 = *(const u32x4*)((const bf16_t*)(F.ws + WS_KB) + (m0 + c) * 256 + h * 64 + 8 * w);
+    const bf16_t* VB = (const bf16_t*)(F.ws + WS_VB);
+    { const int idx = F.tid, j = idx >> 4, ch = idx & 15; P.v0 = *(const u32x4*)(VB + (m0 + j) * 512 + h * 128 + ch * 8); }
+    { const int idx = F.tid + 512, j = idx >> 4, ch = idx & 15; P.v1 = *(const u32x4*)(VB + (m0 + j) * 512 + h * 128 + ch * 8); }
+}
+__device__ __forceinline__ void gla_intra_unit(Frame& F, int l, int unit, const IntraPre& P) {
     const int b = unit >> 8, n = (unit >> 2) & 63, h = unit & 3;
     const int tid = F.tid, lane = F.lane, r32 = lane & 31, hi = lane >> 5, w = F.wave;
     const size_t m0 = (size_t)b * SEQ + 64 * n;
-    const bf16_t* QB = (const bf16_t*)(F.ws + WS_QB); const bf16_t* KB = (const bf16_t*)(F.ws + WS_KB); const bf16_t* VB = (const bf16_t*)(F.ws + WS_VB); const bf16_t* LR = (const bf16_t*)(F.ws + WS_LR);
     bf16_t* QD = (bf16_t*)(F.ws + WS_QD);
     LAS unsigned char* L = F.lds;
-    for (int idx = tid; idx < 1024; idx += 512) { const int j = idx >> 4, ch = idx & 15;
-        const u32x4 vv = *(const u32x4*)(VB + (m0 + j) * 512 + h * 128 + ch * 8);
-        *(LAS u32x4*)(L + 49152 + ((ch >> 2) * 4 + (j >> 4)) * 1024 + (j & 15) * 64 + (ch & 3) * 16) = vv; }
+    { const int idx = tid, j = idx >> 4, ch = idx & 15; *(LAS u32x4*)(L + 49152 + ((ch >> 2) * 4 + (j >> 4)) * 1024 + (j & 15) * 64 + (ch & 3) * 16) = P.v0; }
+    { const int idx = tid + 512, j = idx >> 4, ch = idx & 15; *(LAS u32x4*)(L + 49152 + ((ch >> 2) * 4 + (j >> 4)) * 1024 + (j & 15) * 64 + (ch & 3) * 16) = P.v1; }
     {
         const int c = lane;
         float lrf[32];
-        { const u32x4* lp = (const u32x4*)(LR + (m0 + c) * 32);
-#pragma unroll
-          for (int q = 0; q < 4; ++q) { const u32x4 x = lp[q]; lrf[8 * q + 0] = bflo(x.x); lrf[8 * q + 1] = bfhi(x.x); lrf[8 * q + 2] = bflo(x.y); lrf[8 * q + 3] = bfhi(x.y); lrf[8 * q + 4] = bflo(x.z); lrf[8 * q + 5] = bfhi(x.z); lrf[8 * q + 6] = bflo(x.w); lrf[8 * q + 7] = bfhi(x.w); } }
-        const u32x4 q8 = *(const u32x4*)(QB + (m0 + c) * 256 + h * 64 + 8 * w), k8 = *(const u32x4*)(KB + (m0 + c) * 256 + h * 64 + 8 * w);
+#pragma unroll
+        for (int q = 0; q < 4; ++q) { const u32x4 x = P.lr[q]; lrf[8 * q + 0] = bflo(x.x); lrf[8 * q + 1] = bfhi(x.x); lrf[8 * q + 2] = bflo(x.y); lrf[8 * q + 3] = bfhi(x.y); lrf[8 * q + 4] = bflo(x.z); lrf[8 * q + 5] = bfhi(x.z); lrf[8 * q + 6] = bflo(x.w); lrf[8 * q + 7] = bfhi(x.w); }
+        const u32x4 q8 = P.q8, k8 = P.k8;
         const float qv[8] = {bflo(q8.x), bfhi(q8.x), bflo(q8.y), bfhi(q8.y), bflo(q8.z), bfhi(q8.z), bflo(q8.w), bfhi(q8.w)};
         const float kv[8] = {bflo(k8.x), bfhi(k8.x), bflo(k8.y), bfhi(k8.y), bflo(k8.z), bfhi(k8.z), bflo(k8.w), bfhi(k8.w)};
-        const float* wu = par(F, l, PAR_WDU); const float* bd = par(F, l, PAR_BDEC);
+        const LAS float* WUl = (const LAS float*)(L + 65536) + 8 * w; const LAS float* BDl = (const LAS float*)(L + 73728) + 8 * w;
         float* DEC = (float*)(F.ws + WS_DEC) + (size_t)unit * 128;
 #pragma unroll
         for (int dir = 0; dir < 2; ++dir) {
-            float qd[8], kd[8], ke[8];
+            float lg[8];
+            { const f32x4 b0 = *(const LAS f32x4*)(BDl + dir * 64), b1 = *(const LAS f32x4*)(BDl + dir * 64 + 4);
+              lg[0] = b0.x; lg[1] = b0.y; lg[2] = b0.z; lg[3] = b0.w; lg[4] = b1.x; lg[5] = b1.y; lg[6] = b1.z; lg[7] = b1.w; }
+#pragma unroll
+            for (int r = 0; r < 16; ++r) {
+                const f32x4 w0 = *(const LAS f32x4*)(WUl + (dir * 16 + r) * 64), w1 = *(const LAS f32x4*)(WUl + (dir * 16 + r) * 64 + 4);
+                const float x = lrf[dir * 16 + r];
+                lg[0] += x * w0.x; lg[1] += x * w0.y; lg[2] += x * w0.z; lg[3] += x * w0.w; lg[4] += x * w1.x; lg[5] += x * w1.y; lg[6] += x * w1.z; lg[7] += x * w1.w;
+            }
+            float qd[8], kd[8], ke[8], dc[8];
 #pragma unroll
             for (int d = 0; d < 8; ++d) {
-                const int dd = h * 64 + 8 * w + d;
-                float lg = bd[dir * 256 + dd];
-#pragma unroll
-                for (int r = 0; r < 16; ++r) lg += lrf[dir * 16 + r] * wu[(dir * 16 + r) * 256 + dd];
-                const float tt = ex2(-fabsf(lg) * LOG2E);
-                const float la2 = (fminf(lg, 0.f) * LOG2E - __builtin_amdgcn_logf(1.0f + tt)) * (1.0f / 16.0f);
+                const float tt = ex2(-fabsf(lg[d]) * LOG2E);
+                const float la2 = (fminf(lg[d], 0.f) * LOG2E - __builtin_amdgcn_logf(1.0f + tt)) * (1.0f / 16.0f);
                 const float pre = wave_prefix(la2, lane);
                 const float tot = __shfl(pre, 63);
                 const float bb = dir == 0 ? pre : (tot - pre + la2);
                 const float e1 = ex2(bb), e2 = ex2(-bb), e3 = ex2(tot - bb);
-                qd[d] = qv[d] * e1; kd[d] = kv[d] * e2; ke[d] = kv[d] * e3;
-                if (lane == 0) DEC[dir * 64 + 8 * w + d] = ex2(tot);
-            }
+                qd[d] = qv[d] * e1; kd[d] = kv[d] * e2; ke[d] = kv[d] * e3; dc[d] = ex2(tot);
+            }
+            if (lane == 0) { *(f32x4*)(DEC + dir * 64 + 8 * w) = (f32x4){dc[0], dc[1], dc[2], dc[3]}; *(f32x4*)(DEC + dir * 64 + 8 * w + 4) = (f32x4){dc[4], dc[5], dc[6], dc[7]}; }
             u32x4 a, bq, cq;
             a.x = cvtpk(qd[0], qd[1]); a.y = cvtpk(qd[2], qd[3]); a.z = cvtpk(qd[4], qd[5]); a.w = cvtpk(qd[6], qd[7]);
             bq.x = cvtpk(kd[0], kd[1]); bq.y = cvtpk(kd[2], kd[3]); bq.z = cvtpk(kd[4], kd[5]); bq.w = cvtpk(kd[6], kd[7]);
@@ -761,7 +779,7 @@
             *(LAS u32x4*)(L + 32768 + dir * 8192 + ((w >> 2) * 4 + (c >> 4)) * 1024 + (c & 15) * 64 + (w & 3) * 16) = cq;
         }
     }
-    __syncthreads();
+    asm volatile("s_waitcnt lgkmcnt(0)\n\ts_barrier" ::: "memory");
     const int vperm = ((lane >> 4) & 1) * 32 + (lane & 3) * 8 + (4 * hi + ((lane & 15) >> 2)) * 64;
     const int vnat = ((lane >> 4) & 1) * 32 + (lane & 3) * 8 + (8 * hi + ((lane & 15) >> 2)) * 64;
     {
@@ -789,7 +807,7 @@
                 const bf16x8 v0 = mk8(vtr(vb), vtr(vb + 512)), v1 = mk8(vtr(vb + 1024), vtr(vb + 1024 + 512));
                 o = MFMA32(p0, v0, o); o = MFMA32(p1, v1, o);
             }
-        st_tile((unsigned*)(F.ws + WS_OI) + ((size_t)unit * 8 + ct * 4 + dvt) * 512, o, lane);
+        st_nat((bf16_t*)(F.ws + WS_OI) + (m0 + 32 * ct) * 512 + h * 128 + 32 * dvt, o, r32, hi);
     }
     {
         const int dkt = w & 1, dvt = w >> 1;
@@ -806,7 +824,27 @@
             st_tile((unsigned*)(F.ws + WS_U) + (((size_t)unit * 2 + dir) * 8 + dkt * 4 + dvt) * 512, u, lane);
         }
     }
-    __syncthreads();
+    asm volatile("s_waitcnt lgkmcnt(0)\n\ts_barrier" ::: "memory");
+}
+__device__ __forceinline__ void gla_intra_phase(Frame& F, int l) {
+    int u = F.bid; if (u >= 2048) return;
+    IntraPre cur, nxt; int hs = -1;
+    gla_intra_load(F, u, cur);
+#pragma unroll 1
+    for (; u < 2048; u += F.G) {
+        const int un = u + F.G; const bool hn = un < 2048;
+        if (hn) gla_intra_load(F, un, nxt);
+        const int h = u & 3;
+        if (h != hs) {
+            const float* wu = par(F, l, PAR_WDU); const float* bd = par(F, l, PAR_BDEC);
+            for (int i = F.tid; i < 2048; i += 512) ((LAS float*)(F.lds + 65536))[i] = wu[(i >> 6) * 256 + h * 64 + (i & 63)];
+            if (F.tid < 128) ((LAS float*)(F.lds + 73728))[F.tid] = bd[(F.tid >> 6) * 256 + h * 64 + (F.tid & 63)];
+            hs = h;
+            asm volatile("s_waitcnt lgkmcnt(0)\n\ts_barrier" ::: "memory");
+        }
+        gla_intra_unit(F, l, u, cur);
+        if (hn) cur = nxt;
+    }
 }
 __device__ __forceinline__ void gla_scan(Frame& F, int chain) {
     const int b = chain >> 3, h = (chain >> 1) & 3, dir = chain & 1;
@@ -845,48 +883,33 @@
             S0[2 * i] = S0[2 * i] * d0[(2 * i) >> 2][(2 * i) & 3] + bflo(u0[i]); S0[2 * i + 1] = S0[2 * i + 1] * d0[(2 * i + 1) >> 2][(2 * i + 1) & 3] + bfhi(u0[i]);
             S1[2 * i] = S1[2 * i] * d1[(2 * i) >> 2][(2 * i) & 3] + bflo(u1[i]); S1[2 * i + 1] = S1[2 * i + 1] * d1[(2 * i + 1) >> 2][(2 * i + 1) & 3] + bfhi(u1[i]);
         }
-        unsigned* op = (unsigned*)(F.ws + WS_OT) + (size_t)dir * (8 * MiB) + ((size_t)unit * 8 + dvt) * 512;
-        st_tile(op, oi[0], lane); st_tile(op + 4 * 512, oi[1], lane);
-    }
-}
-__device__ __forceinline__ void gla_final_unit(Frame& F, int l, int unit) {
-    const int b = unit >> 8, n = (unit >> 2) & 63, h = unit & 3;
-    const int tid = F.tid, lane = F.lane, r32 = lane & 31, hi = lane >> 5, w = F.wave;
-    const size_t m0 = (size_t)b * SEQ + 64 * n;
-    LAS float* Fz = (LAS float*)F.lds;
-    {
-        const int ct = w & 1, dvt = w >> 1;
-        const size_t toff = ((size_t)unit * 8 + ct * 4 + dvt) * 512;
-        f32x16 o = f32x16{};
-        ld_tile_add((const unsigned*)(F.ws + WS_OI) + toff, o, lane);
-        ld_tile_add((const unsigned*)(F.ws + WS_OT) + toff, o, lane);
-        ld_tile_add((const unsigned*)(F.ws + WS_OT) + 8 * MiB + toff, o, lane);
-#pragma unroll
-        for (int r = 0; r < 16; ++r) Fz[(32 * ct + crow(r, hi)) * 132 + 32 * dvt + r32] = o[r];
-    }
-    __syncthreads();
-    {
-        const int row = tid >> 3, c0 = (tid & 7) * 16;
-        f32x4 v[4]; float s = 0.f;
-#pragma unroll
-        for (int q = 0; q < 4; ++q) { v[q] = *(const LAS f32x4*)(Fz + row * 132 + c0 + 4 * q); s += (v[q].x * v[q].x + v[q].y * v[q].y) + (v[q].z * v[q].z + v[q].w * v[q].w); }
-        s += __shfl_xor(s, 1); s += __shfl_xor(s, 2); s += __shfl_xor(s, 4);
+        bf16_t* op = (bf16_t*)(F.ws + WS_OT) + (size_t)dir * T * 512 + m0 * 512 + h * 128 + 32 * dvt;
+        st_nat(op, oi[0], r32, hi); st_nat(op + 32 * 512, oi[1], r32, hi);
+    }
+}
+__device__ __forceinline__ void gla_final_stream(Frame& F, int l) {
+    const u32x4* OI = (const u32x4*)(F.ws + WS_OI); const u32x4* OF = (const u32x4*)(F.ws + WS_OT); const u32x4* OBk = OF + (size_t)T * 512 / 8;
+    const u32x4* OG = (const u32x4*)(F.ws + WS_OG); u32x4* OUT = (u32x4*)(F.ws + WS_OB);
+    const float* gn = par(F, l, PAR_GLAG) + (F.tid & 15) * 8;
+    const f32x4 g0 = *(const f32x4*)gn, g1 = *(const f32x4*)(gn + 4);
+    const float gg[8] = {g0.x, g0.y, g0.z, g0.w, g1.x, g1.y, g1.z, g1.w};
+    const int n16 = T * 512 / 8, stride = F.G * 512;
+#pragma unroll 2
+    for (int idx = F.bid * 512 + F.tid; idx < n16; idx += stride) {
+        const u32x4 a = OI[idx], b = OF[idx], c = OBk[idx], g = OG[idx];
+        float v[8] = {bflo(a.x) + bflo(b.x) + bflo(c.x), bfhi(a.x) + bfhi(b.x) + bfhi(c.x), bflo(a.y) + bflo(b.y) + bflo(c.y), bfhi(a.y) + bfhi(b.y) + bfhi(c.y),
+                      bflo(a.z) + bflo(b.z) + bflo(c.z), bfhi(a.z) + bfhi(b.z) + bfhi(c.z), bflo(a.w) + bflo(b.w) + bflo(c.w), bfhi(a.w) + bfhi(b.w) + bfhi(c.w)};
+        const float og[8] = {bflo(g.x), bfhi(g.x), bflo(g.y), bfhi(g.y), bflo(g.z), bfhi(g.z), bflo(g.w), bfhi(g.w)};
+        float s = 0.f;
+#pragma unroll
+        for (int e = 0; e < 8; ++e) s += v[e] * v[e];
+        s += __shfl_xor(s, 1); s += __shfl_xor(s, 2); s += __shfl_xor(s, 4); s += __shfl_xor(s, 8);
         const float rs = __builtin_amdgcn_rsqf(s * (1.0f / 128.0f) + EPS);
-        const float* gn = par(F, l, PAR_GLAG) + c0;
-        const bf16_t* ogp = (const bf16_t*)(F.ws + WS_OG) + (m0 + row) * 512 + h * 128 + c0;
-        const u32x4 g0 = *(const u32x4*)ogp, g1 = *(const u32x4*)(ogp + 8);
-        const float og[16] = {bflo(g0.x), bfhi(g0.x), bflo(g0.y), bfhi(g0.y), bflo(g0.z), bfhi(g0.z), bflo(g0.w), bfhi(g0.w), bflo(g1.x), bfhi(g1.x), bflo(g1.y), bfhi(g1.y), bflo(g1.z), bfhi(g1.z), bflo(g1.w), bfhi(g1.w)};
-        float r_[16];
-#pragma unroll
-        for (int q = 0; q < 4; ++q)
-#pragma unroll
-            for (int e = 0; e < 4; ++e) r_[4 * q + e] = v[q][e] * rs * gn[4 * q + e] * og[4 * q + e];
-        bf16_t* op = (bf16_t*)(F.ws + WS_OB) + (m0 + row) * 512 + h * 128 + c0;
-        u32x4 a, bq; a.x = cvtpk(r_[0], r_[1]); a.y = cvtpk(r_[2], r_[3]); a.z = cvtpk(r_[4], r_[5]); a.w = cvtpk(r_[6], r_[7]);
-        bq.x = cvtpk(r_[8], r_[9]); bq.y = cvtpk(r_[10], r_[11]); bq.z = cvtpk(r_[12], r_[13]); bq.w = cvtpk(r_[14], r_[15]);
-        *(u32x4*)op = a; *(u32x4*)(op + 8) = bq;
-    }
-    __syncthreads();
+#pragma unroll
+        for (int e = 0; e < 8; ++e) v[e] = v[e] * rs * gg[e] * og[e];
+        u32x4 o; o.x = cvtpk(v[0], v[1]); o.y = cvtpk(v[2], v[3]); o.z = cvtpk(v[4], v[5]); o.w = cvtpk(v[6], v[7]);
+        OUT[idx] = o;
+    }
 }
 
 __global__ void __launch_bounds__(512, 2) fwd_kernel(Args args) {
@@ -909,72 +932,73 @@
 #define SEAM(k) do { if (IN(k) && IN((k) + 1)) xcd_barrier(bar); } while (0)
     float* SSb = (float*)(F.ws + WS_SS);
 
-    if (PM(0) && IN(0)) { FRESH(); p0_prologue(F, args); }
+#define REPS(j) (((j) == PROBE_PHASE && hi_ - lo > 1) ? 1 + PROBE_REPS : 1)
+#define PHASE_BEGIN(j) for (int rep = 0; rep < REPS(j); ++rep) { const bool dry = rep + 1 < REPS(j); (void)dry; FRESH();
+#define PHASE_END() if (dry) xcd_barrier(bar); }
+    if (PM(0) && IN(0)) { PHASE_BEGIN(0) p0_prologue(F, args); PHASE_END() }
     SEAM(0);
 #pragma unroll 1
     for (int l = 0; l < 2; ++l) {
         const int pb = 1 + 8 * l;
         unsigned char* wl = F.ws + WS_W + (size_t)l * W_LAYER;
-        if (PM(1) && IN(pb + 0)) {
+        if (PM(1) && IN(pb + 0)) { PHASE_BEGIN(1)
             {
                 pg8::Gemm g{(const bf16_t*)(F.ws + WS_XB), (const bf16_t*)(wl + W_INA), DM, DM, DM};
-                pg8::Sched S; S.init(T, 3072, 1, F.G, F.bid, (size_t)256 * DM * 2, 0, (size_t)256 * DM * 2, 0);
+                pg8::Sched S; S.init(T, 3072, 1, F.G, F.bid, 256 * DM * 2, 0, 256 * DM * 2, 0);
                 EpiQKV E{F.ws, SSb + (size_t)(2 * l) * T, par(F, l, PAR_GKA)};
                 pg8::gemm_phase<EpiQKV, true, true>(F.lds, g, S, E);
             }
             if (l == 0) {
                 pg8::Gemm g{(const bf16_t*)(F.ws + WS_MB), (const bf16_t*)(F.ws + WS_W + W_MKV), DM, DM, DM};
-                pg8::Sched S; S.init(TMEM, 1024, 2, F.G, F.bid, (size_t)256 * DM * 2, 0, (size_t)256 * DM * 2, W_LAYER);
+                pg8::Sched S; S.init(TMEM, 1024, 2, F.G, F.bid, 256 * DM * 2, 0, 256 * DM * 2, (unsigned)W_LAYER);
                 EpiRowScale<0> E{(bf16_t*)(F.ws + WS_KVM), 1024, (size_t)TMEM * 1024, (const float*)(F.ws + WS_MSS)};
                 pg8::gemm_phase<EpiRowScale<0>, true, true>(F.lds, g, S, E);
             }
-        }
+        PHASE_END() }
         SEAM(pb + 0);
-        if (PM(2) && IN(pb + 1)) { FRESH(); for (int u = F.bid; u < 2048; u += F.G) gla_intra_unit(F, l, u); }
+        if (PM(2) && IN(pb + 1)) { PHASE_BEGIN(2) gla_intra_phase(F, l); PHASE_END() }
         SEAM(pb + 1);
-        if (PM(3) && IN(pb + 2)) {
-            FRESH();
+        if (PM(3) && IN(pb + 2)) { PHASE_BEGIN(3)
             if (F.bid < 64) gla_scan(F, F.bid);
             else { const int nb = F.G - 64;
-                for (int u = F.bid - 64; u < 512 + 256; u += nb) { if (u < 512) winattn_unit(F, l, u); else memattn_unit(F, l, u - 512); } }
-        }
+                for (int u = F.bid - 64; u < 512 + 256; u += nb) { if (u < 512) winattn_unit(F, l, u, dry); else memattn_unit(F, l, u - 512, dry); } }
+        PHASE_END() }
         SEAM(pb + 2);
-        if (PM(4) && IN(pb + 3)) {
-            FRESH();
-            for (int u = F.bid; u < 2048; u += F.G) gla_final_unit(F, l, u);
+        if (PM(4) && IN(pb + 3)) { PHASE_BEGIN(4)
+            gla_final_stream(F, l);
             pg8::Gemm g{(const bf16_t*)(F.ws + WS_XB), (const bf16_t*)(wl + W_ING), DM, DM, DM};
-            pg8::Sched S; S.init(T, 3072, 1, F.G, F.bid, (size_t)256 * DM * 2, 0, (size_t)256 * DM * 2, 0);
+            pg8::Sched S; S.init(T, 3072, 1, F.G, F.bid, 256 * DM * 2, 0, 256 * DM * 2, 0);
             EpiRowScale<1> E{(bf16_t*)(F.ws + WS_G), 3072, 0, SSb + (size_t)(2 * l) * T};
             pg8::gemm_phase<EpiRowScale<1>, true, true>(F.lds, g, S, E);
-        }
+        PHASE_END() }
         SEAM(pb + 3);
-        if (PM(5) && IN(pb + 4)) {
+        if (PM(5) && IN(pb + 4)) { PHASE_BEGIN(5)
             pg8::Gemm g{(const bf16_t*)(F.ws + WS_QA), (const bf16_t*)(wl + W_BR), 512, 1536, 512};
-            pg8::Sched S; S.init(T, 1024, 3, F.G, F.bid, (size_t)256 * 512 * 2, 32 * MiB, (size_t)256 * 1536 * 2, 512 * 2);
+            pg8::Sched S; S.init(T, 1024, 3, F.G, F.bid, 256 * 512 * 2, 32 * MiB, 256 * 1536 * 2, 512 * 2);
             EpiMerge E{(const bf16_t*)(F.ws + WS_G), (bf16_t*)(F.ws + WS_MG)};
             pg8::gemm_phase<EpiMerge, true, true>(F.lds, g, S, E);
-        }
+        PHASE_END() }
         SEAM(pb + 4);
-        if (PM(6) && IN(pb + 5)) {
+        if (PM(6) && IN(pb + 5)) { PHASE_BEGIN(6)
             pg8::Gemm g{(const bf16_t*)(F.ws + WS_MG), (const bf16_t*)(wl + W_OUT), DM, DM, DM};
-            pg8::Sched S; S.init(T, 1024, 1, F.G, F.bid, (size_t)256 * DM * 2, 0, (size_t)256 * DM * 2, 0);
-            EpiRes E{F.out, F.out, (bf16_t*)(F.ws + WS_XB), SSb + (size_t)(2 * l + 1) * T};
+            pg8::Sched S; S.init(T, 1024, 1, F.G, F.bid, 256 * DM * 2, 0, 256 * DM * 2, 0);
+            EpiRes E{l == 0 ? args.in[I_X] : F.out, F.out, (bf16_t*)(F.ws + WS_XB), SSb + (size_t)(2 * l + 1) * T, dry};
             pg8::gemm_phase<EpiRes, true, true>(F.lds, g, S, E);
-        }
+        PHASE_END() }
         SEAM(pb + 5);
-        if (PM(7) && IN(pb + 6)) {
+        if (PM(7) && IN(pb + 6)) { PHASE_BEGIN(7)
             pg8::Gemm g{(const bf16_t*)(F.ws + WS_XB), (const bf16_t*)(wl + W_FI), DM, DM, DM};
-            pg8::Sched S; S.init(T, 2 * DFF, 1, F.G, F.bid, (size_t)256 * DM * 2, 0, (size_t)256 * DM * 2, 0);
+            pg8::Sched S; S.init(T, 2 * DFF, 1, F.G, F.bid, 256 * DM * 2, 0, 256 * DM * 2, 0);
             EpiFFN E{(bf16_t*)(F.ws + WS_H), SSb + (size_t)(2 * l + 1) * T};
             pg8::gemm_phase<EpiFFN, true, true>(F.lds, g, S, E);
-        }
+        PHASE_END() }
         SEAM(pb + 6);
-        if (PM(8) && IN(pb + 7)) {
+        if (PM(8) && IN(pb + 7)) { PHASE_BEGIN(8)
             pg8::Gemm g{(const bf16_t*)(F.ws + WS_H), (const bf16_t*)(wl + W_FO), DFF, DFF, DFF};
-            pg8::Sched S; S.init(T, 1024, 1, F.G, F.bid, (size_t)256 * DFF * 2, 0, (size_t)256 * DFF * 2, 0);
-            EpiRes E{F.out, F.out, l == 0 ? (bf16_t*)(F.ws + WS_XB) : nullptr, SSb + (size_t)(2 * l + 2) * T};
+            pg8::Sched S; S.init(T, 1024, 1, F.G, F.bid, 256 * DFF * 2, 0, 256 * DFF * 2, 0);
+            EpiRes E{F.out, F.out, l == 0 ? (bf16_t*)(F.ws + WS_XB) : nullptr, SSb + (size_t)(2 * l + 2) * T, dry};
             pg8::gemm_phase<EpiRes, true, true>(F.lds, g, S, E);
-        }
+        PHASE_END() }
         SEAM(pb + 7);
     }
 #undef IN
```

After: 3.247 ms. 9.3% less time.
